# Kernel tuning notes

Hardware: AMD Instinct MI355X
Metric: run time of the kernel (lower is better)

## Reference

```python
import math
import jax, jax.numpy as jnp
from jax import lax


D_MODEL = 2048
BATCH = 1
SEQ = 8192
DEPTH = 4

N_MIXERS = 3
NORM_EPS = 1e-6
D_FF = 5632

SSD_EXPAND = 2
SSD_D_INNER = SSD_EXPAND * D_MODEL
SSD_HEAD_DIM = 64
SSD_N_HEADS = SSD_D_INNER // SSD_HEAD_DIM
SSD_N_GROUPS = 8
SSD_HEADS_PER_GROUP = SSD_N_HEADS // SSD_N_GROUPS
SSD_D_STATE = 128
SSD_CONV = 4
SSD_CHUNK = 128
SSD_CONV_DIM = SSD_D_INNER + 2 * SSD_N_GROUPS * SSD_D_STATE
SSD_IN_DIM = SSD_D_INNER + SSD_CONV_DIM + SSD_N_HEADS
SSD_DT_MIN = 1e-3
SSD_DT_MAX = 1e-1

GLA_N_HEADS = 4
GLA_D_K = D_MODEL // 2
GLA_D_V = D_MODEL
GLA_HEAD_K = GLA_D_K // GLA_N_HEADS
GLA_HEAD_V = GLA_D_V // GLA_N_HEADS
GLA_GATE_RANK = 16
GLA_GATE_TAU = 16.0
GLA_CHUNK = 64
GLA_IN_DIM = 2 * GLA_D_K + 2 * GLA_D_V + GLA_GATE_RANK

SGU_WIDTH = 2 * D_MODEL
SGU_N_GROUPS = 8
SGU_GROUP_DIM = SGU_WIDTH // SGU_N_GROUPS
SGU_CHUNK = 128

N_SSD = len(range(0, DEPTH, N_MIXERS))
N_GLA = len(range(1, DEPTH, N_MIXERS))
N_SGU = len(range(2, DEPTH, N_MIXERS))


def _tril(n):
    return jnp.tril(jnp.ones((n, n), dtype=bool))


def rms_norm(x, w):
    xf = x.astype(jnp.float32)
    xf = xf * lax.rsqrt(jnp.mean(xf * xf, axis=-1, keepdims=True) + NORM_EPS)
    return (xf * w.astype(jnp.float32)).astype(x.dtype)


def grouped_rms_norm(x, w, groups):
    shp = x.shape
    xg = x.astype(jnp.float32).reshape(shp[:-1] + (groups, shp[-1] // groups))
    xg = xg * lax.rsqrt(jnp.mean(xg * xg, axis=-1, keepdims=True) + NORM_EPS)
    return (xg.reshape(shp) * w.astype(jnp.float32)).astype(x.dtype)


def swiglu_ffn(x, w_in, w_out):
    gate, up = jnp.split(x @ w_in, 2, axis=-1)
    return (jax.nn.silu(gate) * up) @ w_out


def causal_depthwise_conv(x, w, b):
    k_width = w.shape[-1]
    seq = x.shape[1]
    xp = jnp.pad(x, ((0, 0), (k_width - 1, 0), (0, 0)))
    y = b
    for k in range(k_width):
        y = y + xp[:, k:k + seq, :] * w[:, k]
    return y


def ssd_mixer(h, w_in, conv_w, conv_b, dt_bias, a_log, d_skip, norm_w, w_out):
    f32 = jnp.float32
    b, l, _ = h.shape
    Q, G, J, P, N = SSD_CHUNK, SSD_N_GROUPS, SSD_HEADS_PER_GROUP, SSD_HEAD_DIM, SSD_D_STATE
    c = l // Q
    z, xbc, dt = jnp.split(h @ w_in, [SSD_D_INNER, SSD_D_INNER + SSD_CONV_DIM], axis=-1)
    xbc = jax.nn.silu(causal_depthwise_conv(xbc, conv_w, conv_b))
    xs, bm, cm = jnp.split(xbc, [SSD_D_INNER, SSD_D_INNER + G * N], axis=-1)
    xs = xs.astype(f32).reshape(b, c, Q, G, J, P)
    bm = bm.astype(f32).reshape(b, c, Q, G, N)
    cm = cm.astype(f32).reshape(b, c, Q, G, N)
    dt = jax.nn.softplus(dt.astype(f32) + dt_bias.astype(f32)).reshape(b, c, Q, G, J)
    a = -jnp.exp(a_log.astype(f32)).reshape(G, J)
    acum = jnp.cumsum((dt * a).transpose(0, 1, 3, 4, 2), axis=-1)
    xdt = xs * dt[..., None]
    seg = acum[..., :, None] - acum[..., None, :]
    decay = jnp.exp(jnp.where(_tril(Q), seg, -jnp.inf))
    cb = jnp.einsum('bctgn,bcsgn->bcgts', cm, bm)
    scores = cb[:, :, :, None] * decay
    y_diag = jnp.einsum('bcgjts,bcsgjp->bctgjp', scores, xdt)
    decay_to_end = jnp.exp(acum[..., -1:] - acum)
    chunk_states = jnp.einsum('bcsgn,bcgjs,bcsgjp->bcgjpn', bm, decay_to_end, xdt)
    chunk_decay = jnp.exp(acum[..., -1])

    def step(state, inp):
        s_c, a_c = inp
        return state * a_c[..., None, None] + s_c, state

    _, prev = lax.scan(step, jnp.zeros((b, G, J, P, N), f32),
                       (jnp.moveaxis(chunk_states, 1, 0), jnp.moveaxis(chunk_decay, 1, 0)))
    prev = jnp.moveaxis(prev, 0, 1)
    y_off = jnp.einsum('bctgn,bcgjpn,bcgjt->bctgjp', cm, prev, jnp.exp(acum))
    y = y_diag + y_off + d_skip.astype(f32).reshape(G, J, 1) * xs
    y = y.reshape(b, l, SSD_D_INNER)
    y = grouped_rms_norm(y * jax.nn.silu(z.astype(f32)), norm_w, SSD_N_GROUPS)
    return y.astype(h.dtype) @ w_out


def gla_mixer(h, w_in, w_gate2, b_gate, norm_w, w_out):
    f32 = jnp.float32
    b, l, _ = h.shape
    H, K, V, Q = GLA_N_HEADS, GLA_HEAD_K, GLA_HEAD_V, GLA_CHUNK
    c = l // Q
    q, k, v, r, g_low = jnp.split(h @ w_in, [GLA_D_K, 2 * GLA_D_K, 2 * GLA_D_K + GLA_D_V,
                                             2 * GLA_D_K + 2 * GLA_D_V], axis=-1)
    log_a = jax.nn.log_sigmoid((g_low @ w_gate2 + b_gate).astype(f32)) / GLA_GATE_TAU

    def heads(t, d):
        return t.astype(f32).reshape(b, c, Q, H, d).transpose(0, 3, 1, 2, 4)

    q = heads(q, K) * (K ** -0.5)
    k = heads(k, K)
    v = heads(v, V)
    bcum = jnp.cumsum(heads(log_a, K), axis=3)
    ref = bcum[:, :, :, Q // 2:Q // 2 + 1, :]
    att = jnp.einsum('bhctk,bhcsk->bhcts', q * jnp.exp(bcum - ref), k * jnp.exp(ref - bcum))
    att = jnp.where(_tril(Q), att, 0.0)
    o_intra = jnp.einsum('bhcts,bhcsv->bhctv', att, v)
    q_in = q * jnp.exp(bcum)
    k_out = k * jnp.exp(bcum[..., -1:, :] - bcum)
    a_end = jnp.exp(bcum[..., -1, :])

    def step(S, inp):
        qc, kc, vc, ac = inp
        o = jnp.einsum('bhtk,bhkv->bhtv', qc, S)
        S = S * ac[..., None] + jnp.einsum('bhsk,bhsv->bhkv', kc, vc)
        return S, o

    xs = (jnp.moveaxis(q_in, 2, 0), jnp.moveaxis(k_out, 2, 0), jnp.moveaxis(v, 2, 0), jnp.moveaxis(a_end, 2, 0))
    _, o_inter = lax.scan(step, jnp.zeros((b, H, K, V), f32), xs)
    o = o_intra + jnp.moveaxis(o_inter, 0, 2)
    o = o.transpose(0, 2, 3, 1, 4).reshape(b, l, H, V)
    o = rms_norm(o, norm_w).reshape(b, l, GLA_D_V) * jax.nn.silu(r.astype(f32))
    return o.astype(h.dtype) @ w_out


def sgu_mixer(h, w_in, b_in, norm_w, w_s, b_s, w_out):
    b, l, _ = h.shape
    c = l // SGU_CHUNK
    zz = jax.nn.gelu(h @ w_in + b_in, approximate=False)
    u, v = jnp.split(zz, 2, axis=-1)
    v = rms_norm(v, norm_w).reshape(b, c, SGU_CHUNK, SGU_N_GROUPS, SGU_GROUP_DIM)
    w_causal = jnp.where(_tril(SGU_CHUNK), w_s, 0.0)
    sv = jnp.einsum('gts,bcsgd->bctgd', w_causal, v) + b_s.T[:, :, None]
    y = u * sv.reshape(b, l, SGU_WIDTH).astype(u.dtype)
    return y @ w_out


def setup_inputs(seed: int = 0) -> dict:
    key = jax.random.key(seed)
    ks = jax.random.split(key, 25)
    f32 = jnp.float32

    def nrm(k, shape, scale):
        return jax.random.normal(k, shape, f32) * scale

    def gain(k, shape):
        return 1.0 + 0.02 * jax.random.normal(k, shape, f32)

    dt = jnp.exp(jax.random.uniform(ks[8], (N_SSD, SSD_N_HEADS), f32,
                                    math.log(SSD_DT_MIN), math.log(SSD_DT_MAX)))
    return {
        'x': jax.random.normal(ks[0], (BATCH, SEQ, D_MODEL), f32),
        'ffn_norm': gain(ks[1], (DEPTH, 2, D_MODEL)),
        'ffn_w_in': nrm(ks[2], (DEPTH, 2, D_MODEL, 2 * D_FF), D_MODEL ** -0.5),
        'ffn_w_out': nrm(ks[3], (DEPTH, 2, D_FF, D_MODEL), D_FF ** -0.5),
        'mix_norm': gain(ks[4], (DEPTH, D_MODEL)),
        'ssd_w_in': nrm(ks[5], (N_SSD, D_MODEL, SSD_IN_DIM), D_MODEL ** -0.5),
        'ssd_conv_w': nrm(ks[6], (N_SSD, SSD_CONV_DIM, SSD_CONV), SSD_CONV ** -0.5),
        'ssd_conv_b': nrm(ks[7], (N_SSD, SSD_CONV_DIM), 0.02),
        'ssd_dt_bias': dt + jnp.log(-jnp.expm1(-dt)),
        'ssd_a_log': jnp.log(jax.random.uniform(ks[9], (N_SSD, SSD_N_HEADS), f32, 1.0, 16.0)),
        'ssd_d': 1.0 + 0.1 * jax.random.normal(ks[10], (N_SSD, SSD_N_HEADS), f32),
        'ssd_norm': gain(ks[11], (N_SSD, SSD_D_INNER)),
        'ssd_w_out': nrm(ks[12], (N_SSD, SSD_D_INNER, D_MODEL), SSD_D_INNER ** -0.5),
        'gla_w_in': nrm(ks[13], (N_GLA, D_MODEL, GLA_IN_DIM), D_MODEL ** -0.5),
        'gla_w_gate2': nrm(ks[14], (N_GLA, GLA_GATE_RANK, GLA_D_K), GLA_GATE_RANK ** -0.5),
        'gla_b_gate': nrm(ks[15], (N_GLA, GLA_D_K), 0.1),
        'gla_norm': gain(ks[16], (N_GLA, GLA_HEAD_V)),
        'gla_w_out': nrm(ks[17], (N_GLA, GLA_D_V, D_MODEL), GLA_D_V ** -0.5),
        'sgu_w_in': nrm(ks[18], (N_SGU, D_MODEL, 2 * SGU_WIDTH), D_MODEL ** -0.5),
        'sgu_b_in': nrm(ks[19], (N_SGU, 2 * SGU_WIDTH), 0.02),
        'sgu_norm': gain(ks[20], (N_SGU, SGU_WIDTH)),
        'sgu_w_s': nrm(ks[21], (N_SGU, SGU_N_GROUPS, SGU_CHUNK, SGU_CHUNK), SGU_CHUNK ** -0.5),
        'sgu_b_s': 1.0 + 0.1 * jax.random.normal(ks[22], (N_SGU, SGU_N_GROUPS, SGU_CHUNK), f32),
        'sgu_w_out': nrm(ks[23], (N_SGU, SGU_WIDTH, D_MODEL), SGU_WIDTH ** -0.5),
        'final_norm': gain(ks[24], (D_MODEL,)),
    }


def reference(x, ffn_norm, ffn_w_in, ffn_w_out, mix_norm,
              ssd_w_in, ssd_conv_w, ssd_conv_b, ssd_dt_bias, ssd_a_log, ssd_d, ssd_norm, ssd_w_out,
              gla_w_in, gla_w_gate2, gla_b_gate, gla_norm, gla_w_out,
              sgu_w_in, sgu_b_in, sgu_norm, sgu_w_s, sgu_b_s, sgu_w_out,
              final_norm):
    h = x
    for i in range(DEPTH):
        h = h + 0.5 * swiglu_ffn(rms_norm(h, ffn_norm[i, 0]), ffn_w_in[i, 0], ffn_w_out[i, 0])
        hn = rms_norm(h, mix_norm[i])
        kind, j = i % N_MIXERS, i // N_MIXERS
        if kind == 0:
            m = ssd_mixer(hn, ssd_w_in[j], ssd_conv_w[j], ssd_conv_b[j], ssd_dt_bias[j],
                          ssd_a_log[j], ssd_d[j], ssd_norm[j], ssd_w_out[j])
        elif kind == 1:
            m = gla_mixer(hn, gla_w_in[j], gla_w_gate2[j], gla_b_gate[j], gla_norm[j], gla_w_out[j])
        else:
            m = sgu_mixer(hn, sgu_w_in[j], sgu_b_in[j], sgu_norm[j], sgu_w_s[j], sgu_b_s[j], sgu_w_out[j])
        h = h + m
        h = h + 0.5 * swiglu_ffn(rms_norm(h, ffn_norm[i, 1]), ffn_w_in[i, 1], ffn_w_out[i, 1])
    return rms_norm(h, final_norm)
```

## Files before the change

kernel.hip:

```cpp
#include <hip/hip_runtime.h>
#include <cstdio>
#include <cstdint>
#ifndef MK_PER_PHASE
#define MK_PER_PHASE 0
#endif
#ifndef PROBE_DUP
#define PROBE_DUP 0
#endif
#undef MK_PER_PHASE
#define MK_PER_PHASE 0
namespace pg8 {
#define PG8_LAS __attribute__((address_space(3)))
typedef unsigned short bf16_t;
typedef short bf16x8 __attribute__((ext_vector_type(8)));
typedef float f32x4 __attribute__((ext_vector_type(4)));
typedef unsigned u32x4 __attribute__((ext_vector_type(4)));
constexpr int BM = 256, BK = 64, HALF = 128, HTB = HALF * BK * 2  , STAGE_BYTES = 8 * HTB, NXCD = 8, WGM = 8;

__host__ __device__ __forceinline__ int lds_byte(int r, int c) { const int st = (r >> 4) * 2 + (c >> 5), rr = r & 15, cc = c & 31, ob = rr * 64 + cc * 2; return st * 1024 + (ob ^ (((ob >> 9) & 1) << 5)); }
__host__ __device__ __forceinline__ void stage_rc(int b, int& R, int& C) { const int st = b / 1024, sb = b % 1024, swz = sb ^ (((sb >> 9) & 1) << 5); R = (st >> 1) * 16 + swz / 64; C = (st & 1) * 32 + (swz % 64) / 2; }
__host__ __device__ __forceinline__ int perm32(int rho) { const int n = rho >> 4, i = rho & 15; return 8 * (i >> 2) + 4 * n + (i & 3); }

struct Unit { int pm, pn; };
struct Gemm { const bf16_t* A; const bf16_t* Bt; int M, N, K; };

struct StaticOrder {
    int nM, nN, nwg, G, c;
    __host__ __device__ void init(int M, int N, int G_, int c_) { nM = M / BM; nN = N / BM; nwg = nM * nN; G = G_; c = c_; }
    __host__ __device__ bool next(int i, Unit& u) const {
        const long L = (long)i * G + c; if (L >= nwg) return false;
        int wgid = (int)L; { const int q = nwg / NXCD, r = nwg % NXCD, xcd = wgid % NXCD, off = wgid / NXCD; wgid = (xcd < r ? xcd * (q + 1) : r * (q + 1) + (xcd - r) * q) + off; }
        const int nig = WGM * nN, gid = wgid / nig, fm = gid * WGM, gsz = (nM - fm) < WGM ? (nM - fm) : WGM;
        u.pm = fm + ((wgid % nig) % gsz); u.pn = (wgid % nig) / gsz; return true;
    }
    __device__ __forceinline__ void a_ready(const Unit&) const {}
    __device__ __forceinline__ void done(const Unit&) const {}
};
__device__ __forceinline__ unsigned cvt_pk_bf16(float lo, float hi) { unsigned r; asm volatile("v_cvt_pk_bf16_f32 %0, %1, %2" : "=v"(r) : "v"(lo), "v"(hi)); return r; }
typedef float f32x2 __attribute__((ext_vector_type(2)));
__device__ __forceinline__ f32x2 gelu_pk(f32x2 v) {
    const f32x2 av = __builtin_elementwise_abs(v), d = av * 0.2316418882f + 1.0f;
    f32x2 t; t.x = __builtin_amdgcn_rcpf(d.x); t.y = __builtin_amdgcn_rcpf(d.y);
    f32x2 q = t * 0.5307027145f + (-0.7265760135f); q = q * t + 0.7107068705f; q = q * t + (-0.142248368f); q = q * t + 0.127414796f; q = q * t;
    const f32x2 s = (v * v) * (-0.72134752044f);
    f32x2 e; e.x = __builtin_amdgcn_exp2f(s.x); e.y = __builtin_amdgcn_exp2f(s.y);
    const f32x2 m = v * (q * e), r = v - m;
    f32x2 o; o.x = v.x < 0.f ? m.x : r.x; o.y = v.y < 0.f ? m.y : r.y; return o;
}
__device__ __forceinline__ float silu_f(float x) { return x / (1.0f + __expf(-x)); }
__device__ __forceinline__ u32x4 pack8(const f32x4 v0, const f32x4 v1) { u32x4 w; w.x = cvt_pk_bf16(v0[0], v0[1]); w.y = cvt_pk_bf16(v0[2], v0[3]); w.z = cvt_pk_bf16(v1[0], v1[1]); w.w = cvt_pk_bf16(v1[2], v1[3]); return w; }

struct EpiSwiGLU {
    static constexpr bool PERM = true, AFTER_DRAIN = false;
    bf16_t* O; int ldc;
    __device__ __forceinline__ void operator()(const f32x4 (&acc)[2][2][4][2], const Unit& u, int wr, int wc, int fr, int fq) const {
        const int row0 = u.pm * BM + wr * 64 + fr, col0 = u.pn * HALF + wc * 32 + 8 * fq;
#pragma unroll
        for (int ai = 0; ai < 2; ++ai)
#pragma unroll
            for (int m = 0; m < 4; ++m) { bf16_t* rowp = O + (size_t)(row0 + ai * HALF + m * 16) * ldc + col0;
                f32x4 o0, o1;
#pragma unroll
                for (int i = 0; i < 4; ++i) { o0[i] = silu_f(acc[ai][0][m][0][i]) * acc[ai][1][m][0][i]; o1[i] = silu_f(acc[ai][0][m][1][i]) * acc[ai][1][m][1][i]; }
                *(u32x4*)rowp = pack8(o0, o1); }
    }
};
struct EpiResid {
    static constexpr bool PERM = false, AFTER_DRAIN = false;
    float* H; int ldc; float scale;
    __device__ __forceinline__ void operator()(const f32x4 (&acc)[2][2][4][2], const Unit& u, int wr, int wc, int fr, int fq) const {
        const int row0 = u.pm * BM + wr * 64 + fr, col0 = u.pn * BM + wc * 32 + 4 * fq;
#pragma unroll
        for (int ai = 0; ai < 2; ++ai)
#pragma unroll
            for (int m = 0; m < 4; ++m) { float* rowp = H + (size_t)(row0 + ai * HALF + m * 16) * ldc + col0;
#pragma unroll
                for (int bj = 0; bj < 2; ++bj)
#pragma unroll
                    for (int n = 0; n < 2; ++n) { f32x4* p = (f32x4*)(rowp + bj * HALF + n * 16); *p = *p + acc[ai][bj][m][n] * scale; } }
    }
};
struct EpiBf16X {
    static constexpr bool PERM = true, AFTER_DRAIN = false;
    bf16_t* O; int ldc; const float* bias; int npn_main; float* X; int nx;
    __device__ __forceinline__ void operator()(const f32x4 (&acc)[2][2][4][2], const Unit& u, int wr, int wc, int fr, int fq) const {
        const int row0 = u.pm * BM + wr * 64 + fr;
        if (u.pn < npn_main) {
            const int col0 = u.pn * BM + wc * 32 + 8 * fq;
            f32x4 bv[2][2];
#pragma unroll
            for (int bj = 0; bj < 2; ++bj)
#pragma unroll
                for (int n = 0; n < 2; ++n) bv[bj][n] = bias ? *(const f32x4*)(bias + col0 + bj * HALF + 4 * n) : (f32x4){0.f, 0.f, 0.f, 0.f};
#pragma unroll
            for (int ai = 0; ai < 2; ++ai)
#pragma unroll
                for (int m = 0; m < 4; ++m) { bf16_t* rowp = O + (size_t)(row0 + ai * HALF + m * 16) * ldc + col0;
#pragma unroll
                    for (int bj = 0; bj < 2; ++bj) { f32x4 v0 = acc[ai][bj][m][0] + bv[bj][0], v1 = acc[ai][bj][m][1] + bv[bj][1];
                        if (bias) { f32x2 a = gelu_pk((f32x2){v0[0], v0[1]}), b = gelu_pk((f32x2){v0[2], v0[3]}), c = gelu_pk((f32x2){v1[0], v1[1]}), d = gelu_pk((f32x2){v1[2], v1[3]});
                            v0 = (f32x4){a.x, a.y, b.x, b.y}; v1 = (f32x4){c.x, c.y, d.x, d.y}; }
                        *(u32x4*)(rowp + bj * HALF) = pack8(v0, v1); } }
        } else {
            const int c0 = wc * 32 + 8 * fq;
            if (c0 < nx) {
#pragma unroll
                for (int ai = 0; ai < 2; ++ai)
#pragma unroll
                    for (int m = 0; m < 4; ++m) { float* rowp = X + (size_t)(row0 + ai * HALF + m * 16) * nx + c0;
                        *(f32x4*)rowp = acc[ai][0][m][0]; *(f32x4*)(rowp + 4) = acc[ai][0][m][1]; }
            }
        }
    }
};
template <class Epi, class Sched, bool ALIGN_EPI = false, bool SP2 = false>
__device__ __forceinline__ void gemm_phase(PG8_LAS unsigned char* lds, const Gemm g, const Sched& S, const Epi& E) {
    int tid_ = threadIdx.x; asm volatile("" : "+v"(tid_));
    const int tid = tid_, wid = __builtin_amdgcn_readfirstlane(tid >> 6), lane = tid & 63, wr = wid >> 2, wc = wid & 3, fr = lane & 15, fq = lane >> 4;
    const int K = g.K, nt = K / BK;
    unsigned voffA[2], voffB[2];
#pragma unroll
    for (int i = 0; i < 2; ++i) { int R, C; stage_rc(tid * 16 + i * 8192, R, C); const int Rb = Epi::PERM ? ((R & ~31) + perm32(R & 31)) : R;
        voffA[i] = (unsigned)(R * K + C) * 2u; voffB[i] = (unsigned)(Rb * K + C) * 2u; }
    const size_t kstep = (size_t)(BK * 2);
    const size_t hstep = (size_t)HALF * K * 2;
    const size_t tstep = 2 * hstep;
    const unsigned ldsw = (unsigned)wid * 1024u;
    const int aoff = lds_byte(wr * 64 + fr, fq * 8), boff = lds_byte(wc * 32 + fr, fq * 8);
#define PG8_SA(b, h) (((b) * 2 + (h)) * HTB)
#define PG8_SB(b, h) ((4 + (b) * 2 + (h)) * HTB)
#define PG8_STAGE(bufoff, gbase, voff) do { _Pragma("unroll") for (int _i = 0; _i < 2; ++_i) \
        __builtin_amdgcn_global_load_lds((const unsigned*)((const char*)(gbase) + (voff)[_i]), (PG8_LAS unsigned*)(lds + (bufoff) + ldsw + _i * 8192), 16, 0, 0); } while (0)
#define PG8_LDA(dst, b, h) do { _Pragma("unroll") for (int m = 0; m < 4; ++m) _Pragma("unroll") for (int k = 0; k < 2; ++k) dst[m][k] = *(const PG8_LAS bf16x8*)(lds + PG8_SA(b, h) + aoff + m * 2048 + k * 1024); } while (0)
#define PG8_LDB(dst, b, h) do { _Pragma("unroll") for (int n = 0; n < 2; ++n) _Pragma("unroll") for (int k = 0; k < 2; ++k) dst[n][k] = *(const PG8_LAS bf16x8*)(lds + PG8_SB(b, h) + boff + n * 2048 + k * 1024); } while (0)
#define PG8_MMA(ai, bj, At, Bt) do { __builtin_amdgcn_s_setprio(1); _Pragma("unroll") for (int m = 0; m < 4; ++m) _Pragma("unroll") for (int n = 0; n < 2; ++n) _Pragma("unroll") for (int k = 0; k < 2; ++k) \
        acc[ai][bj][m][n] = __builtin_amdgcn_mfma_f32_16x16x32_bf16(Bt[n][k], At[m][k], acc[ai][bj][m][n], 0, 0, 0); __builtin_amdgcn_s_setprio(0); } while (0)
#define PG8_WAIT_V(n) asm volatile("s_waitcnt vmcnt(" #n ")" ::: "memory")
#define PG8_WAIT_L(n) asm volatile("s_waitcnt lgkmcnt(" #n ")" ::: "memory")
#define PG8_BAR __builtin_amdgcn_s_barrier()
#define PG8_SCHED __builtin_amdgcn_sched_barrier(0)
    Unit cur, nxt; int ui = 0;
    if (!S.next(0, cur)) return;
    f32x4 acc[2][2][4][2];
#pragma unroll
    for (int a = 0; a < 2; ++a)
#pragma unroll
        for (int b = 0; b < 2; ++b)
#pragma unroll
            for (int m = 0; m < 4; ++m)
#pragma unroll
                for (int n = 0; n < 2; ++n) acc[a][b][m][n] = (f32x4){0.f, 0.f, 0.f, 0.f};
    bf16x8 At[4][2], B0[2][2], B1[2][2];
    const char* cA = (const char*)g.A + (size_t)cur.pm * tstep; const char* cB = (const char*)g.Bt + (size_t)cur.pn * tstep;
    S.a_ready(cur);
    if constexpr (SP2) {
        PG8_STAGE(PG8_SB(0, 0), cB, voffB); PG8_STAGE(PG8_SB(0, 1), cB + hstep, voffB); PG8_STAGE(PG8_SA(0, 0), cA, voffA); PG8_STAGE(PG8_SA(0, 1), cA + hstep, voffA);
        if (wr == 1) PG8_BAR;
        PG8_WAIT_V(2); PG8_BAR;
        PG8_STAGE(PG8_SB(1, 0), cB + kstep, voffB); PG8_STAGE(PG8_SA(1, 0), cA + kstep, voffA); PG8_STAGE(PG8_SB(1, 1), cB + hstep + kstep, voffB);
        PG8_WAIT_V(6); PG8_BAR;
    } else {
        PG8_STAGE(PG8_SB(0, 0), cB, voffB); PG8_STAGE(PG8_SA(0, 0), cA, voffA); PG8_STAGE(PG8_SB(0, 1), cB + hstep, voffB); PG8_STAGE(PG8_SA(0, 1), cA + hstep, voffA);
        if (wr == 1) PG8_BAR;
        PG8_WAIT_V(4); PG8_BAR;
        PG8_STAGE(PG8_SB(1, 0), cB + kstep, voffB); PG8_STAGE(PG8_SA(1, 0), cA + kstep, voffA); PG8_STAGE(PG8_SB(1, 1), cB + hstep + kstep, voffB);
        PG8_WAIT_V(6); PG8_BAR;
    }
    for (;;) {
        const bool has_next = S.next(ui + 1, nxt);
        const char* nA = has_next ? (const char*)g.A + (size_t)nxt.pm * tstep : cA; const char* nB = has_next ? (const char*)g.Bt + (size_t)nxt.pn * tstep : cB;
        for (int t = 0; t < nt; t += 2) {
            const bool last = (t == nt - 2);
            const char* a1 = cA + (size_t)(t + 1) * kstep;
            const char* a2 = last ? nA : cA + (size_t)(t + 2) * kstep; const char* b2 = last ? nB : cB + (size_t)(t + 2) * kstep;
            const char* a3 = a2 + kstep; const char* b3 = b2 + kstep;
            if (last && has_next) S.a_ready(nxt);
            if constexpr (SP2) {
            PG8_LDB(B0, 0, 0); PG8_LDB(B1, 0, 1); PG8_SCHED; PG8_LDA(At, 0, 0); PG8_STAGE(PG8_SA(1, 1), a1 + hstep, voffA);
            PG8_WAIT_V(8); PG8_WAIT_L(0); PG8_BAR; PG8_MMA(0, 0, At, B0); PG8_MMA(0, 1, At, B1); PG8_BAR; PG8_SCHED;
            PG8_LDA(At, 0, 1); PG8_STAGE(PG8_SB(0, 0), b2, voffB); PG8_STAGE(PG8_SB(0, 1), b2 + hstep, voffB); PG8_STAGE(PG8_SA(0, 0), a2, voffA);
            PG8_WAIT_V(8); PG8_WAIT_L(0); PG8_BAR; PG8_MMA(1, 0, At, B0); PG8_MMA(1, 1, At, B1); PG8_BAR; PG8_SCHED;
            PG8_LDB(B0, 1, 0); PG8_LDB(B1, 1, 1); PG8_SCHED; PG8_LDA(At, 1, 0); PG8_STAGE(PG8_SA(0, 1), a2 + hstep, voffA);
            PG8_WAIT_V(8); PG8_WAIT_L(0); PG8_BAR; PG8_MMA(0, 0, At, B0); PG8_MMA(0, 1, At, B1); PG8_BAR; PG8_SCHED;
            PG8_LDA(At, 1, 1); PG8_STAGE(PG8_SB(1, 0), b3, voffB); PG8_STAGE(PG8_SB(1, 1), b3 + hstep, voffB); PG8_STAGE(PG8_SA(1, 0), a3, voffA);
            PG8_WAIT_V(8); PG8_WAIT_L(0); PG8_BAR; PG8_MMA(1, 0, At, B0); PG8_MMA(1, 1, At, B1); PG8_BAR; PG8_SCHED;
            } else {
            PG8_LDB(B0, 0, 0); PG8_SCHED; PG8_LDA(At, 0, 0); PG8_STAGE(PG8_SA(1, 1), a1 + hstep, voffA);
            PG8_WAIT_L(8); PG8_BAR; PG8_WAIT_L(0); PG8_MMA(0, 0, At, B0); PG8_BAR; PG8_SCHED;
            PG8_LDB(B1, 0, 1); PG8_STAGE(PG8_SB(0, 0), b2, voffB);
            PG8_BAR; PG8_WAIT_L(0); PG8_MMA(0, 1, At, B1); PG8_BAR;
            PG8_LDA(At, 0, 1); PG8_STAGE(PG8_SA(0, 0), a2, voffA);
            PG8_BAR; PG8_WAIT_L(0); PG8_MMA(1, 0, At, B0); PG8_BAR; PG8_SCHED;
            PG8_STAGE(PG8_SB(0, 1), b2 + hstep, voffB);
            PG8_WAIT_V(6); PG8_BAR; PG8_MMA(1, 1, At, B1); PG8_BAR;
            PG8_LDB(B0, 1, 0); PG8_SCHED; PG8_LDA(At, 1, 0); PG8_STAGE(PG8_SA(0, 1), a2 + hstep, voffA);
            PG8_WAIT_L(8); PG8_BAR; PG8_WAIT_L(0); PG8_MMA(0, 0, At, B0); PG8_BAR; PG8_SCHED;
            PG8_LDB(B1, 1, 1); PG8_STAGE(PG8_SB(1, 0), b3, voffB);
            PG8_BAR; PG8_WAIT_L(0); PG8_MMA(0, 1, At, B1); PG8_BAR;
            PG8_LDA(At, 1, 1); PG8_STAGE(PG8_SA(1, 0), a3, voffA);
            PG8_BAR; PG8_WAIT_L(0); PG8_MMA(1, 0, At, B0); PG8_BAR; PG8_SCHED;
            PG8_STAGE(PG8_SB(1, 1), b3 + hstep, voffB);
            PG8_WAIT_V(6); PG8_BAR; PG8_MMA(1, 1, At, B1); PG8_BAR;
            }
        }
        if constexpr (ALIGN_EPI) { if (wr == 0) PG8_BAR; }
        if constexpr (!Epi::AFTER_DRAIN) { E(acc, cur, wr, wc, fr, fq); S.done(cur); }
        if (!has_next) break;
#pragma unroll
        for (int a = 0; a < 2; ++a)
#pragma unroll
            for (int b = 0; b < 2; ++b)
#pragma unroll
                for (int m = 0; m < 4; ++m)
#pragma unroll
                    for (int n = 0; n < 2; ++n) acc[a][b][m][n] = (f32x4){0.f, 0.f, 0.f, 0.f};
        cur = nxt; cA = nA; cB = nB; ++ui;
        if constexpr (ALIGN_EPI) { if (wr == 1) PG8_BAR; }
    }
    PG8_WAIT_V(0);
    if constexpr (!ALIGN_EPI) { if (wr == 0) PG8_BAR; }
    PG8_BAR;
    if constexpr (Epi::AFTER_DRAIN) { E.fused(acc, cur, wr, wc, fr, fq, lds, wid, lane); S.done(cur); }
#undef PG8_SA
#undef PG8_SB
#undef PG8_STAGE
#undef PG8_LDA
#undef PG8_LDB
#undef PG8_MMA
#undef PG8_WAIT_V
#undef PG8_WAIT_L
#undef PG8_BAR
#undef PG8_SCHED
}
}
constexpr int SEQ = 8192, DM = 2048, DFF = 5632, DEPTH = 4, NWAVES = 8;
constexpr float EPS = 1e-6f;
constexpr int S_DI = 4096, S_NH = 64, S_P = 64, S_G = 8, S_N = 128, S_CONVD = 6144, S_IN = 10304, S_INP = 10496, S_ZX = 10240;
constexpr int G_H = 4, G_DK = 1024, G_DV = 2048, G_HK = 256, G_HV = 512, G_R = 16, G_IN = 6160, G_INP = 6400, G_QKVR = 6144;
constexpr int U_W = 4096, U_G = 8, U_GD = 512, U_Q = 128;

constexpr size_t MiB = 1u << 20;
constexpr size_t WS_CTL = 0, CTL_ZERO_BYTES = 1 * MiB;
constexpr size_t SZ_FFN_IN = (size_t)2 * DFF * DM * 2, SZ_FFN_OUT = (size_t)DM * DFF * 2;
constexpr size_t SZ_SSD_IN = (size_t)S_INP * DM * 2, SZ_SSD_OUT = (size_t)DM * S_DI * 2;
constexpr size_t WS_W_FFN_IN = 1 * MiB;
constexpr size_t WS_W_FFN_OUT = WS_W_FFN_IN + 8 * SZ_FFN_IN;
constexpr size_t WS_W_SSD_IN = WS_W_FFN_OUT + 8 * SZ_FFN_OUT;
constexpr size_t WS_W_SSD_OUT = WS_W_SSD_IN + 2 * SZ_SSD_IN;
constexpr size_t WS_W_GLA_IN = WS_W_SSD_OUT + 2 * SZ_SSD_OUT;
constexpr size_t WS_W_GLA_OUT = WS_W_GLA_IN + (size_t)G_INP * DM * 2;
constexpr size_t WS_W_SGU_IN = WS_W_GLA_OUT + (size_t)DM * G_DV * 2;
constexpr size_t WS_W_SGU_OUT = WS_W_SGU_IN + (size_t)2 * U_W * DM * 2;
constexpr size_t WS_W_END = WS_W_SGU_OUT + (size_t)DM * U_W * 2;
constexpr size_t WS_H = (WS_W_END + MiB - 1) / MiB * MiB;
constexpr size_t WS_HN = WS_H + (size_t)SEQ * DM * 4;
constexpr size_t WS_BIG = WS_HN + (size_t)SEQ * DM * 2;
constexpr size_t WS_MIX = WS_BIG + (size_t)SEQ * S_ZX * 2;
constexpr size_t WS_SCR = WS_MIX + (size_t)SEQ * 4096 * 2;
constexpr size_t WS_SCR_BYTES = 512 * MiB;
constexpr size_t WS_END = WS_SCR + WS_SCR_BYTES;
static_assert(WS_H % 256 == 0 && WS_W_SSD_IN % 256 == 0 && WS_W_GLA_IN % 256 == 0, "alignment");
constexpr size_t SC_XC = 0;
constexpr size_t SC_DTR = SC_XC + (size_t)SEQ * S_CONVD * 2;
constexpr size_t SC_DT = SC_DTR + (size_t)SEQ * 64 * 4;
constexpr size_t SC_ST = SC_DT + (size_t)SEQ * 64 * 4;
constexpr size_t SC_PV = SC_ST + (size_t)64 * 64 * 64 * 128 * 4;
constexpr size_t SC_CD = SC_PV + (size_t)64 * 64 * 64 * 128 * 2;
constexpr size_t SC_SSD_END = SC_CD + 64 * 64 * 4;
constexpr size_t SC_GL = 0;
constexpr size_t SC_BC = SC_GL + (size_t)SEQ * 16 * 4;
constexpr size_t SC_KV = SC_BC + (size_t)SEQ * 1024 * 4;
constexpr size_t SC_SP = SC_KV + (size_t)128 * 4 * 512 * 256 * 4;
constexpr size_t SC_GLA_END = SC_SP + (size_t)128 * 4 * 512 * 256 * 2;
constexpr size_t SC_RS = 0;
static_assert(SC_SSD_END <= WS_SCR_BYTES && SC_GLA_END <= WS_SCR_BYTES, "scratch map");
constexpr int CW_BAR = 4096;

constexpr int RING_OFF = 0, RING_BYTES = 131072;
constexpr int LDS_BYTES = 163840;
constexpr int LDSCTL_OFF = LDS_BYTES - 1024, MISC_OFF = LDSCTL_OFF + 320;

#define GAS __attribute__((address_space(1)))
#define LAS __attribute__((address_space(3)))
typedef unsigned short bf16;
typedef unsigned v4u __attribute__((ext_vector_type(4)));
typedef unsigned v2u __attribute__((ext_vector_type(2)));
typedef float f32x4 __attribute__((ext_vector_type(4)));
#define LDS_WAIT() asm volatile("s_waitcnt lgkmcnt(0)" ::: "memory")
__device__ __forceinline__ unsigned f2bf(float f) { unsigned u = __builtin_bit_cast(unsigned, f); return (u + 0x7fffu + ((u >> 16) & 1u)) >> 16; }
__device__ __forceinline__ unsigned pk2(float lo, float hi) { return f2bf(lo) | (f2bf(hi) << 16); }
__device__ __forceinline__ float bf_lo(unsigned w) { return __builtin_bit_cast(float, w << 16); }
__device__ __forceinline__ float bf_hi(unsigned w) { return __builtin_bit_cast(float, w & 0xffff0000u); }
__device__ __forceinline__ float bf2f(bf16 b) { return __builtin_bit_cast(float, (unsigned)b << 16); }
__device__ __forceinline__ float silu(float x) { return x / (1.0f + __expf(-x)); }
__device__ __forceinline__ float softplus(float x) { return x > 20.f ? x : log1pf(__expf(x)); }
__device__ __forceinline__ float wave_sum(float v) {
#pragma unroll
    for (int o = 1; o < 64; o <<= 1) v += __shfl_xor(v, o);
    return v;
}
#define XB_TMO      128
#define XB_XCNT(j)  (256  + 64 * (j))
#define XB_XSUB(j)  (1280 + 64 * (j))
#define XB_XGEN(j)  (2304 + 64 * (j))
#define XB_TOP      3328
#define XB_TOPGEN   3392
#define XCD_BAR_WORDS 3456
#define XB_SPIN_CAP (1u << 18)

__device__ __forceinline__ unsigned xb_ld(unsigned* p)              { return __hip_atomic_load(p, __ATOMIC_RELAXED, __HIP_MEMORY_SCOPE_AGENT); }
__device__ __forceinline__ unsigned xb_add(unsigned* p, unsigned v) { return __hip_atomic_fetch_add(p, v, __ATOMIC_RELAXED, __HIP_MEMORY_SCOPE_AGENT); }
__device__ __forceinline__ unsigned xb_xcc_id() { return (unsigned)__builtin_amdgcn_s_getreg((3 << 11) | 20) & 0xFu; }
#define XB_SPIN(cond, bar) do { unsigned _sp = 0; while (cond) { __builtin_amdgcn_s_sleep(1); \
    if ((++_sp & 255u) == 0u) { if (xb_ld(&(bar)[XB_TMO])) break; if (_sp > XB_SPIN_CAP) { atomicAdd(&(bar)[XB_TMO], 1u); break; } } } } while (0)

struct XcdBarrier {
    unsigned* bar; unsigned x;
    volatile LAS unsigned* st;
};

__device__ __forceinline__ XcdBarrier xcd_barrier_post(unsigned* bar, volatile LAS unsigned* st) {
    XcdBarrier b; b.bar = bar; b.x = xb_xcc_id(); b.st = st;
    if (threadIdx.x == 0) (void)xb_add(&bar[XB_XCNT(b.x)], 1u);
    return b;
}
__device__ __forceinline__ void xcd_barrier_complete(unsigned* bar, unsigned x, unsigned& nloc, unsigned& nx) {
    const unsigned G = gridDim.x * gridDim.y * gridDim.z;
    unsigned sum, cnt, mine, sp = 0u;
    for (;;) {
        sum = 0u; cnt = 0u; mine = 0u;
#pragma unroll
        for (unsigned j = 0; j < 16; ++j) { const unsigned c = xb_ld(&bar[XB_XCNT(j)]); sum += c; cnt += (c > 0u) ? 1u : 0u; mine = (j == x) ? c : mine; }
        if (sum == G) break;
        __builtin_amdgcn_s_sleep(1);
        if ((++sp & 255u) == 0u) { if (xb_ld(&bar[XB_TMO])) break; if (sp > XB_SPIN_CAP) { atomicAdd(&bar[XB_TMO], 1u); break; } }
    }
    nloc = mine > 0u ? mine : 1u; nx = cnt > 0u ? cnt : 1u;
}

__device__ __forceinline__ void xcd_barrier(const XcdBarrier& b) {
    asm volatile("s_waitcnt vmcnt(0)" ::: "memory");
    __syncthreads();
    if (threadIdx.x == 0) {
        unsigned* bar = b.bar;
        __builtin_amdgcn_s_waitcnt(0);
        unsigned nloc = b.st[0], nx = b.st[1];
        if (nloc == 0u) { xcd_barrier_complete(bar, b.x, nloc, nx); b.st[0] = nloc; b.st[1] = nx; }
        const unsigned old = xb_add(&bar[XB_XSUB(b.x)], 1u);
        const unsigned gen = old / nloc;
        if (old + 1u == (gen + 1u) * nloc) {
            __builtin_amdgcn_fence(__ATOMIC_RELEASE, "agent");
            asm volatile("s_waitcnt vmcnt(0)" ::: "memory");
            const unsigned og = xb_add(&bar[XB_TOP], 1u);
            const unsigned tg = og / nx;
            if (og + 1u == (tg + 1u) * nx) xb_add(&bar[XB_TOPGEN], 1u);
            else XB_SPIN(xb_ld(&bar[XB_TOPGEN]) == tg, bar);
            __builtin_amdgcn_fence(__ATOMIC_ACQUIRE, "agent");
            xb_add(&bar[XB_XGEN(b.x)], 1u);
            asm volatile("s_waitcnt vmcnt(0)" ::: "memory");
        } else {
            XB_SPIN(xb_ld(&bar[XB_XGEN(b.x)]) == gen, bar);
            __builtin_amdgcn_fence(__ATOMIC_ACQUIRE, "agent");
            asm volatile("s_waitcnt vmcnt(0)" ::: "memory");
        }
    }
    __syncthreads();
}

struct Ctx { int tid, lane, wave, G, vcu, gw, NGW, gtid, NT; };

__device__ __forceinline__ void tr_load(f32x4 (&v)[8], const float* W, int Nsrc, int n0, int k0, int lane) {
    const int n = n0 + 4 * (lane & 7); const bool ok = n < Nsrc; const float* p = W + (size_t)(k0 + 8 * (lane >> 3)) * Nsrc + n;
#pragma unroll
    for (int r = 0; r < 8; ++r) v[r] = ok ? *(const f32x4*)(p + (size_t)r * Nsrc) : (f32x4){0.f, 0.f, 0.f, 0.f};
}
__device__ __forceinline__ void tr_store(const f32x4 (&v)[8], bf16* WT, int K, int d0, int k0, int lane) {
    bf16* q = WT + (size_t)(d0 + 4 * (lane & 7)) * K + k0 + 8 * (lane >> 3);
#pragma unroll
    for (int j = 0; j < 4; ++j) { v4u o; o.x = pk2(v[0][j], v[1][j]); o.y = pk2(v[2][j], v[3][j]); o.z = pk2(v[4][j], v[5][j]); o.w = pk2(v[6][j], v[7][j]); *(v4u*)(q + (size_t)j * K) = o; }
}
template <int MODE> __device__ __forceinline__ int tr_src_col(int d0) { if (MODE == 1) { const int pn = d0 >> 8, bj = (d0 >> 7) & 1, j0 = d0 & 127; return bj * DFF + 128 * pn + j0; } return d0; }
template <int MODE> __device__ __forceinline__ void convert_matrix(const Ctx& c, const float* W, int K, int Nsrc, int Ndst, bf16* WT) {
    const int nblk = Ndst / 32, nitems = (K / 64) * nblk;
    constexpr int U = 4;
    for (int it0 = c.gw; it0 < nitems; it0 += U * c.NGW) {
        f32x4 v[U][8];
#pragma unroll
        for (int u = 0; u < U; ++u) { const int it = it0 + u * c.NGW; if (it < nitems) { const int kb = it / nblk, nb = it % nblk; tr_load(v[u], W, Nsrc, tr_src_col<MODE>(32 * nb), 64 * kb, c.lane); } }
#pragma unroll
        for (int u = 0; u < U; ++u) { const int it = it0 + u * c.NGW; if (it < nitems) { const int kb = it / nblk, nb = it % nblk; tr_store(v[u], WT, K, 32 * nb, 64 * kb, c.lane); } }
    }
}

template <bool OUT_BF16> __device__ __forceinline__ void rmsnorm_rows(const Ctx& c, const float* X, const float* gain, void* out) {
    for (int m = c.gw; m < SEQ; m += c.NGW) {
        const f32x4* xr = (const f32x4*)(X + (size_t)m * DM) + c.lane;
        f32x4 v[8]; float s = 0.f;
#pragma unroll
        for (int j = 0; j < 8; ++j) { v[j] = xr[64 * j]; s += (v[j].x * v[j].x + v[j].y * v[j].y) + (v[j].z * v[j].z + v[j].w * v[j].w); }
        const float rs = rsqrtf(wave_sum(s) * (1.f / DM) + EPS);
        const f32x4* gr = (const f32x4*)gain + c.lane;
#pragma unroll
        for (int j = 0; j < 8; ++j) { const f32x4 g = gr[64 * j]; const f32x4 o = v[j] * rs * g;
            if (OUT_BF16) { v2u w; w.x = pk2(o.x, o.y); w.y = pk2(o.z, o.w); *((v2u*)((bf16*)out + (size_t)m * DM) + c.lane + 64 * j) = w; }
            else *((f32x4*)((float*)out + (size_t)m * DM) + c.lane + 64 * j) = o; }
    }
}

__device__ __forceinline__ void ssd_conv_dt(const Ctx& c, const bf16* ZX, const float* cw, const float* cb, const float* DTR, const float* dtb, bf16* XC, float* DT) {
    constexpr int NV = S_CONVD / 8, RB = 8;
    for (int it = c.gtid; it < (SEQ / RB) * NV; it += c.NT) {
        const int tb = (it / NV) * RB, ch = (it % NV) * 8;
        f32x4 w[8]; float bias[8];
#pragma unroll
        for (int j = 0; j < 8; ++j) { w[j] = *(const f32x4*)(cw + (size_t)(ch + j) * 4); bias[j] = cb[ch + j]; }
        v4u x[RB + 3];
#pragma unroll
        for (int r = 0; r < RB + 3; ++r) { const int ts = tb - 3 + r; x[r] = (ts >= 0) ? *(const v4u*)(ZX + (size_t)ts * S_ZX + S_DI + ch) : (v4u){0u, 0u, 0u, 0u}; }
#pragma unroll
        for (int r = 0; r < RB; ++r) { float a[8];
#pragma unroll
            for (int j = 0; j < 8; ++j) a[j] = bias[j];
#pragma unroll
            for (int k = 0; k < 4; ++k) { const unsigned xw[4] = {x[r + k].x, x[r + k].y, x[r + k].z, x[r + k].w};
#pragma unroll
                for (int j = 0; j < 4; ++j) { a[2 * j] += bf_lo(xw[j]) * w[2 * j][k]; a[2 * j + 1] += bf_hi(xw[j]) * w[2 * j + 1][k]; } }
            v4u o; o.x = pk2(silu(a[0]), silu(a[1])); o.y = pk2(silu(a[2]), silu(a[3])); o.z = pk2(silu(a[4]), silu(a[5])); o.w = pk2(silu(a[6]), silu(a[7]));
            *(v4u*)(XC + (size_t)(tb + r) * S_CONVD + ch) = o; }
    }
    for (int it = c.gtid; it < SEQ * 64; it += c.NT) DT[it] = softplus(DTR[it] + dtb[it & 63]);
}
__device__ __forceinline__ void ssd_scan_naive(const Ctx& c, const bf16* XC, const bf16* ZX, const float* DT, const float* a_log, const float* dskip, float* YG) {
    for (int item = c.gw; item < S_NH * S_P; item += c.NGW) {
        const int h = item >> 6, p = item & 63, g = h >> 3;
        const float a = -__expf(a_log[h]), Dh = dskip[h];
        float s0 = 0.f, s1 = 0.f;
        const bf16* xcol = XC + h * 64 + p; const bf16* bcol = XC + S_DI + g * S_N + 2 * c.lane; const bf16* ccol = XC + S_DI + S_G * S_N + g * S_N + 2 * c.lane;
        const bf16* zcol = ZX + h * 64 + p; const float* dtp = DT + h;
        for (int t0 = 0; t0 < SEQ; t0 += 8) {
            float dtv[8], xv[8], zv[8]; unsigned bb[8], cc[8];
#pragma unroll
            for (int j = 0; j < 8; ++j) { const size_t t = t0 + j; dtv[j] = dtp[t * 64]; xv[j] = bf2f(xcol[t * S_CONVD]); zv[j] = bf2f(zcol[t * S_ZX]);
                bb[j] = *(const unsigned*)(bcol + t * S_CONVD); cc[j] = *(const unsigned*)(ccol + t * S_CONVD); }
#pragma unroll
            for (int j = 0; j < 8; ++j) { const float dA = __expf(dtv[j] * a), xd = dtv[j] * xv[j];
                s0 = s0 * dA + xd * bf_lo(bb[j]); s1 = s1 * dA + xd * bf_hi(bb[j]);
                const float y = wave_sum(bf_lo(cc[j]) * s0 + bf_hi(cc[j]) * s1) + Dh * xv[j];
                if (c.lane == 0) YG[(size_t)(t0 + j) * S_DI + h * 64 + p] = y * silu(zv[j]); }
        }
    }
}
__device__ __forceinline__ void ssd_groupnorm(const Ctx& c, const float* YG, const float* nw, bf16* MIX) {
    for (int it = c.gw; it < SEQ * S_G; it += c.NGW) {
        const size_t off = (size_t)it * 512 + 8 * c.lane; const int col = (it & 7) * 512 + 8 * c.lane;
        const f32x4 a = *(const f32x4*)(YG + off), b = *(const f32x4*)(YG + off + 4);
        const float ss = (a.x * a.x + a.y * a.y) + (a.z * a.z + a.w * a.w) + (b.x * b.x + b.y * b.y) + (b.z * b.z + b.w * b.w);
        const float rs = rsqrtf(wave_sum(ss) * (1.f / 512.f) + EPS);
        const f32x4 wa = *(const f32x4*)(nw + col), wb = *(const f32x4*)(nw + col + 4);
        v4u o; o.x = pk2(a.x * rs * wa.x, a.y * rs * wa.y); o.y = pk2(a.z * rs * wa.z, a.w * rs * wa.w); o.z = pk2(b.x * rs * wb.x, b.y * rs * wb.y); o.w = pk2(b.z * rs * wb.z, b.w * rs * wb.w);
        *(v4u*)(MIX + off) = o;
    }
}

__device__ __forceinline__ void gla_gate(const Ctx& c, const float* GL, const float* w2, const float* bg, float* AG) {
    for (int it = c.gtid; it < SEQ * G_DK; it += c.NT) {
        const int t = it >> 10, cc = it & 1023; float x = bg[cc];
#pragma unroll
        for (int r = 0; r < 16; ++r) x += GL[t * 16 + r] * w2[r * G_DK + cc];
        const float ls = -softplus(-x);
        AG[it] = __expf(ls * (1.f / 16.f));
    }
}
__device__ __forceinline__ void gla_scan_naive(const Ctx& c, const bf16* QKVR, const float* AG, float* OG) {
    for (int item = c.gw; item < G_H * G_HV; item += c.NGW) {
        const int h = item >> 9, v = item & 511;
        float S0 = 0.f, S1 = 0.f, S2 = 0.f, S3 = 0.f;
        const float* ap = AG + h * G_HK + 4 * c.lane; const bf16* qp = QKVR + h * G_HK + 4 * c.lane; const bf16* kp = QKVR + G_DK + h * G_HK + 4 * c.lane; const bf16* vp = QKVR + 2 * G_DK + h * G_HV + v;
        for (int t0 = 0; t0 < SEQ; t0 += 4) {
            f32x4 a4[4]; v2u k4[4], q4[4]; float vv[4];
#pragma unroll
            for (int j = 0; j < 4; ++j) { const size_t t = t0 + j; a4[j] = *(const f32x4*)(ap + t * G_DK); k4[j] = *(const v2u*)(kp + t * G_QKVR); q4[j] = *(const v2u*)(qp + t * G_QKVR); vv[j] = bf2f(vp[t * G_QKVR]); }
#pragma unroll
            for (int j = 0; j < 4; ++j) {
                S0 = S0 * a4[j].x + bf_lo(k4[j].x) * vv[j]; S1 = S1 * a4[j].y + bf_hi(k4[j].x) * vv[j]; S2 = S2 * a4[j].z + bf_lo(k4[j].y) * vv[j]; S3 = S3 * a4[j].w + bf_hi(k4[j].y) * vv[j];
                const float o = wave_sum((bf_lo(q4[j].x) * S0 + bf_hi(q4[j].x) * S1) + (bf_lo(q4[j].y) * S2 + bf_hi(q4[j].y) * S3)) * (1.f / 16.f);
                if (c.lane == 0) OG[(size_t)(t0 + j) * G_DV + h * G_HV + v] = o; }
        }
    }
}
__device__ __forceinline__ void gla_outnorm(const Ctx& c, const float* OG, const bf16* QKVR, const float* nw, bf16* MIX) {
    for (int it = c.gw; it < SEQ * G_H; it += c.NGW) {
        const int t = it >> 2, h = it & 3; const size_t off = (size_t)it * 512 + 8 * c.lane;
        const f32x4 a = *(const f32x4*)(OG + off), b = *(const f32x4*)(OG + off + 4);
        const float ss = (a.x * a.x + a.y * a.y) + (a.z * a.z + a.w * a.w) + (b.x * b.x + b.y * b.y) + (b.z * b.z + b.w * b.w);
        const float rs = rsqrtf(wave_sum(ss) * (1.f / 512.f) + EPS);
        const f32x4 wa = *(const f32x4*)(nw + 8 * c.lane), wb = *(const f32x4*)(nw + 8 * c.lane + 4);
        const v4u r = *(const v4u*)(QKVR + (size_t)t * G_QKVR + 2 * G_DK + G_DV + h * G_HV + 8 * c.lane);
        v4u o; o.x = pk2(a.x * rs * wa.x * silu(bf_lo(r.x)), a.y * rs * wa.y * silu(bf_hi(r.x))); o.y = pk2(a.z * rs * wa.z * silu(bf_lo(r.y)), a.w * rs * wa.w * silu(bf_hi(r.y)));
        o.z = pk2(b.x * rs * wb.x * silu(bf_lo(r.z)), b.y * rs * wb.y * silu(bf_hi(r.z))); o.w = pk2(b.z * rs * wb.z * silu(bf_lo(r.w)), b.w * rs * wb.w * silu(bf_hi(r.w)));
        *(v4u*)(MIX + off) = o;
    }
}

__device__ __forceinline__ void sgu_rstd(const Ctx& c, const bf16* ZZ, float* RS) {
    for (int t = c.gw; t < SEQ; t += c.NGW) {
        const v4u* p = (const v4u*)(ZZ + (size_t)t * 8192 + U_W) + c.lane; float s = 0.f;
#pragma unroll
        for (int j = 0; j < 8; ++j) { const v4u x = p[64 * j]; const unsigned w[4] = {x.x, x.y, x.z, x.w};
#pragma unroll
            for (int i = 0; i < 4; ++i) { const float lo = bf_lo(w[i]), hi = bf_hi(w[i]); s += lo * lo + hi * hi; } }
        s = wave_sum(s);
        if (c.lane == 0) RS[t] = rsqrtf(s * (1.f / U_W) + EPS);
    }
}
__device__ __forceinline__ void sgu_mix_naive(const Ctx& c, const bf16* ZZ, const float* RS, const float* WS, const float* BS, const float* nw, bf16* MIX) {
    for (int it = c.gw; it < SEQ * U_G; it += c.NGW) {
        const int g = it & 7, t = it >> 3, c0 = t & ~127, tt = t & 127;
        float acc[8];
#pragma unroll
        for (int j = 0; j < 8; ++j) acc[j] = 0.f;
        const float* wrow = WS + (size_t)g * 16384 + tt * 128;
        for (int s = 0; s <= tt; ++s) { const float w = wrow[s] * RS[c0 + s];
            const v4u x = *(const v4u*)(ZZ + (size_t)(c0 + s) * 8192 + U_W + g * 512 + 8 * c.lane); const unsigned xw[4] = {x.x, x.y, x.z, x.w};
#pragma unroll
            for (int j = 0; j < 4; ++j) { acc[2 * j] += w * bf_lo(xw[j]); acc[2 * j + 1] += w * bf_hi(xw[j]); } }
        const v4u uu = *(const v4u*)(ZZ + (size_t)t * 8192 + g * 512 + 8 * c.lane); const unsigned uw[4] = {uu.x, uu.y, uu.z, uu.w};
        const float b = BS[g * 128 + tt]; const float* nwp = nw + g * 512 + 8 * c.lane;
        v4u o; unsigned ow[4];
#pragma unroll
        for (int j = 0; j < 4; ++j) ow[j] = pk2(bf_lo(uw[j]) * (acc[2 * j] * nwp[2 * j] + b), bf_hi(uw[j]) * (acc[2 * j + 1] * nwp[2 * j + 1] + b));
        o.x = ow[0]; o.y = ow[1]; o.z = ow[2]; o.w = ow[3];
        *(v4u*)(MIX + (size_t)t * U_W + g * 512 + 8 * c.lane) = o;
    }
}
typedef short bf16x8 __attribute__((ext_vector_type(8)));
typedef short s16x4 __attribute__((ext_vector_type(4)));
#define MFMA16(a, b, c) __builtin_amdgcn_mfma_f32_16x16x32_bf16((a), (b), (c), 0, 0, 0)
__device__ __forceinline__ bf16x8 frag_rm(const LAS unsigned char* base, int pitch, int r0, int k0, int lane) {
    return *(const LAS bf16x8*)(base + (r0 + (lane & 15)) * pitch + (k0 + 8 * (lane >> 4)) * 2);
}
__device__ __forceinline__ bf16x8 frag_tr(const LAS unsigned char* base, int pitch, int k0, int c0, int lane) {
    const int g = lane >> 4, q = (lane & 15) >> 2, p = lane & 3;
    const LAS unsigned char* a = base + (k0 + 8 * g + q) * pitch + (c0 + 4 * p) * 2;
    const s16x4 lo = __builtin_amdgcn_ds_read_tr16_b64_v4i16((LAS s16x4*)a);
    const s16x4 hi = __builtin_amdgcn_ds_read_tr16_b64_v4i16((LAS s16x4*)(a + 4 * pitch));
    return (bf16x8){lo[0], lo[1], lo[2], lo[3], hi[0], hi[1], hi[2], hi[3]};
}
__device__ __forceinline__ bf16x8 frag_gl(const bf16* T, size_t ld, int c0, int k0, int lane) {
    return *(const bf16x8*)(T + (size_t)(c0 + (lane & 15)) * ld + k0 + 8 * (lane >> 4));
}
constexpr int QT_PITCH = 144, QT_BYTES = 32 * QT_PITCH;
__device__ __forceinline__ void stage_qtile(LAS unsigned char* xt, const bf16* src, size_t ld, int lane) {
    v4u x[4];
#pragma unroll
    for (int i = 0; i < 4; ++i) x[i] = *(const v4u*)(src + (size_t)((lane >> 3) + 8 * i) * ld + 8 * (lane & 7));
#pragma unroll
    for (int i = 0; i < 4; ++i) *(LAS v4u*)(xt + ((lane >> 3) + 8 * i) * QT_PITCH + 16 * (lane & 7)) = x[i];
}

__device__ __forceinline__ int opaque_v(int x) { asm volatile("" : "+v"(x)); return x; }

__device__ __forceinline__ void sgu_mix(const Ctx& c_, LAS unsigned char* lds, const bf16* ZZ, const float* RS, const float* WS, const float* BS, const float* nw, bf16* MIX) {
    constexpr int WP = 272;
    LAS unsigned char* Wt = lds; LAS unsigned char* xt = lds + 128 * WP + c_.wave * QT_BYTES;
    for (int unit = c_.vcu; unit < (SEQ / U_Q) * U_G; unit += c_.G) {
        const int g = unit & 7, t0 = (unit >> 3) * U_Q;
        Ctx c = c_; c.lane = opaque_v(c_.lane); c.tid = opaque_v(c_.tid);
        for (int it = c.tid; it < 128 * 16; it += NWAVES * 64) {
            const int t = it >> 4, s8 = (it & 15) * 8;
            const f32x4 w0 = *(const f32x4*)(WS + (size_t)g * 16384 + t * 128 + s8), w1 = *(const f32x4*)(WS + (size_t)g * 16384 + t * 128 + s8 + 4);
            const f32x4 r0 = *(const f32x4*)(RS + t0 + s8), r1 = *(const f32x4*)(RS + t0 + s8 + 4);
            float v[8] = {w0.x * r0.x, w0.y * r0.y, w0.z * r0.z, w0.w * r0.w, w1.x * r1.x, w1.y * r1.y, w1.z * r1.z, w1.w * r1.w};
#pragma unroll
            for (int j = 0; j < 8; ++j) v[j] = (s8 + j <= t) ? v[j] : 0.f;
            v4u o; o.x = pk2(v[0], v[1]); o.y = pk2(v[2], v[3]); o.z = pk2(v[4], v[5]); o.w = pk2(v[6], v[7]);
            *(LAS v4u*)(Wt + t * WP + s8 * 2) = o;
        }
        __syncthreads();
        const int d0 = g * U_GD + c.wave * 64;
        f32x4 acc[8][4];
#pragma unroll
        for (int a = 0; a < 8; ++a)
#pragma unroll
            for (int b = 0; b < 4; ++b) acc[a][b] = (f32x4){0.f, 0.f, 0.f, 0.f};
#pragma unroll
        for (int ks = 0; ks < 4; ++ks) {
            stage_qtile(xt, ZZ + (size_t)(t0 + 32 * ks) * (2 * U_W) + U_W + d0, 2 * U_W, c.lane);
            bf16x8 bfr[4];
#pragma unroll
            for (int dt = 0; dt < 4; ++dt) bfr[dt] = frag_tr(xt, QT_PITCH, 0, 16 * dt, c.lane);
#pragma unroll
            for (int tt = 2 * ks; tt < 8; ++tt) {
                const bf16x8 a = frag_rm(Wt, WP, 16 * tt, 32 * ks, c.lane);
#pragma unroll
                for (int dt = 0; dt < 4; ++dt) acc[tt][dt] = MFMA16(a, bfr[dt], acc[tt][dt]);
            }
        }
        const int gq = c.lane >> 4, r = c.lane & 15;
#pragma unroll
        for (int tt = 0; tt < 8; ++tt)
#pragma unroll
            for (int i = 0; i < 4; ++i) { const int tl = 16 * tt + 4 * gq + i; const size_t t = t0 + tl; const float b = BS[g * 128 + tl];
#pragma unroll
                for (int dt = 0; dt < 4; ++dt) { const int col = d0 + 16 * dt + r;
                    const float u = bf2f(ZZ[t * (2 * U_W) + col]);
                    MIX[t * U_W + col] = (bf16)f2bf(u * (acc[tt][dt][i] * nw[col] + b)); } }
        __syncthreads();
    }
}
__device__ __forceinline__ float wave_incl_scan(float x, int lane) {
#pragma unroll
    for (int o = 1; o < 64; o <<= 1) { const float n = __shfl_up(x, o); if (lane >= o) x += n; }
    return x;
}
__device__ __forceinline__ float ssd_dt_acum(const float* DT, const float* a_log, int t0, int h, int lane, LAS float* AC, LAS float* DTL) {
    const float a = -__expf(a_log[h]);
    const float d0 = DT[(size_t)(t0 + 2 * lane) * 64 + h], d1 = DT[(size_t)(t0 + 2 * lane + 1) * 64 + h];
    const float e0 = d0 * a, e1 = d1 * a;
    const float incl = wave_incl_scan(e0 + e1, lane);
    AC[2 * lane] = incl - e1; AC[2 * lane + 1] = incl; DTL[2 * lane] = d0; DTL[2 * lane + 1] = d1;
    return __shfl(incl, 63);
}
constexpr int SS_TP = 272, SS_TILE = 128 * SS_TP;

__device__ __forceinline__ void ssd_states(const Ctx& c_, LAS unsigned char* lds, const bf16* XC, const float* DT, const float* a_log, float* ST, float* CD) {
    LAS unsigned char* Bt = lds; LAS unsigned char* xt = lds + SS_TILE + c_.wave * QT_BYTES;
    LAS float* AC = (LAS float*)(lds + SS_TILE + 8 * QT_BYTES + c_.wave * 1024); LAS float* DTL = AC + 128;
    for (int unit = c_.vcu; unit < (SEQ / 128) * S_G; unit += c_.G) {
        Ctx c = c_; c.lane = opaque_v(c_.lane); c.tid = opaque_v(c_.tid);
        const int g = unit & 7, cc = unit >> 3, t0 = cc * 128, h = g * 8 + c.wave;
        for (int it = c.tid; it < 128 * 16; it += NWAVES * 64) { const int row = it >> 4, ch = it & 15;
            *(LAS v4u*)(Bt + row * SS_TP + ch * 16) = *(const v4u*)(XC + (size_t)(t0 + row) * S_CONVD + S_DI + g * S_N + ch * 8); }
        const float aend = ssd_dt_acum(DT, a_log, t0, h, c.lane, AC, DTL);
        if (c.lane == 0) CD[cc * 64 + h] = __expf(aend);
        __syncthreads();
        f32x4 acc[4][8];
#pragma unroll
        for (int a = 0; a < 4; ++a)
#pragma unroll
            for (int b = 0; b < 8; ++b) acc[a][b] = (f32x4){0.f, 0.f, 0.f, 0.f};
#pragma unroll
        for (int ks = 0; ks < 4; ++ks) {
            {
                v4u x[4];
#pragma unroll
                for (int i = 0; i < 4; ++i) x[i] = *(const v4u*)(XC + (size_t)(t0 + 32 * ks + (c.lane >> 3) + 8 * i) * S_CONVD + h * 64 + 8 * (c.lane & 7));
#pragma unroll
                for (int i = 0; i < 4; ++i) { const int s = 32 * ks + (c.lane >> 3) + 8 * i; const float w = DTL[s] * __expf(aend - AC[s]);
                    v4u o; o.x = pk2(bf_lo(x[i].x) * w, bf_hi(x[i].x) * w); o.y = pk2(bf_lo(x[i].y) * w, bf_hi(x[i].y) * w); o.z = pk2(bf_lo(x[i].z) * w, bf_hi(x[i].z) * w); o.w = pk2(bf_lo(x[i].w) * w, bf_hi(x[i].w) * w);
                    *(LAS v4u*)(xt + ((c.lane >> 3) + 8 * i) * QT_PITCH + 16 * (c.lane & 7)) = o; }
            }
            bf16x8 afr[4];
#pragma unroll
            for (int pt = 0; pt < 4; ++pt) afr[pt] = frag_tr(xt, QT_PITCH, 0, 16 * pt, c.lane);
#pragma unroll
            for (int nt = 0; nt < 8; ++nt) { const bf16x8 b = frag_tr(Bt, SS_TP, 32 * ks, 16 * nt, c.lane);
#pragma unroll
                for (int pt = 0; pt < 4; ++pt) acc[pt][nt] = MFMA16(afr[pt], b, acc[pt][nt]); }
        }
        float* stb = ST + ((size_t)(cc * 64 + h) * 64) * 128;
        const int gq = c.lane >> 4, r = c.lane & 15;
#pragma unroll
        for (int pt = 0; pt < 4; ++pt)
#pragma unroll
            for (int i = 0; i < 4; ++i)
#pragma unroll
                for (int nt = 0; nt < 8; ++nt) { stb[(16 * pt + 4 * gq + i) * 128 + 16 * nt + r] = acc[pt][nt][i]; if (nt == 7) asm volatile("" ::: "memory"); }
        __syncthreads();
    }
}
__device__ __forceinline__ void ssd_chunk_scan(const Ctx& c, const float* ST, const float* CD, bf16* PV) {
    constexpr int NV = 64 * 64 * 128 / 4, CS = 64 * 64 * 128;
    for (int idx = c.gtid; idx < NV; idx += c.NT) {
        const int h = idx >> 11; f32x4 st = (f32x4){0.f, 0.f, 0.f, 0.f};
        for (int c0 = 0; c0 < 64; c0 += 8) {
            f32x4 s[8]; float d[8];
#pragma unroll
            for (int j = 0; j < 8; ++j) { s[j] = *(const f32x4*)(ST + (size_t)(c0 + j) * CS + (size_t)idx * 4); d[j] = CD[(c0 + j) * 64 + h]; }
#pragma unroll
            for (int j = 0; j < 8; ++j) { v2u o; o.x = pk2(st.x, st.y); o.y = pk2(st.z, st.w); *(v2u*)(PV + (size_t)(c0 + j) * CS + (size_t)idx * 4) = o; st = st * d[j] + s[j]; }
        }
    }
}
__device__ __forceinline__ void ssd_out(const Ctx& c_, LAS unsigned char* lds, const bf16* XC, const bf16* ZX, const float* DT, const float* a_log, const float* dskip, const bf16* PV, const float* nw, bf16* MIX) {
    LAS unsigned char* Ct = lds; LAS unsigned char* Bt = lds + SS_TILE; LAS unsigned char* xt = lds + 2 * SS_TILE + c_.wave * QT_BYTES;
    LAS float* AC = (LAS float*)(lds + 2 * SS_TILE + 8 * QT_BYTES + c_.wave * 1024); LAS float* DTL = AC + 128;
    LAS float* RSS = (LAS float*)(lds + 2 * SS_TILE + 8 * QT_BYTES + 8 * 1024);
    for (int unit = c_.vcu; unit < (SEQ / 128) * S_G; unit += c_.G) {
        Ctx c = c_; c.lane = opaque_v(c_.lane); c.tid = opaque_v(c_.tid);
        const int gq = c.lane >> 4, r = c.lane & 15;
        const int g = unit & 7, cc = unit >> 3, t0 = cc * 128, h = g * 8 + c.wave;
        for (int it = c.tid; it < 128 * 16; it += NWAVES * 64) { const int row = it >> 4, ch = it & 15; const bf16* src = XC + (size_t)(t0 + row) * S_CONVD + S_DI + g * S_N + ch * 8;
            *(LAS v4u*)(Bt + row * SS_TP + ch * 16) = *(const v4u*)src; *(LAS v4u*)(Ct + row * SS_TP + ch * 16) = *(const v4u*)(src + S_G * S_N); }
        (void)ssd_dt_acum(DT, a_log, t0, h, c.lane, AC, DTL);
        const float Dh = dskip[h];
        __syncthreads();
        {
            f32x4 cb[8];
#pragma unroll
            for (int st = 0; st < 8; ++st) cb[st] = (f32x4){0.f, 0.f, 0.f, 0.f};
#pragma unroll
            for (int ks = 0; ks < 4; ++ks) { const bf16x8 a = frag_rm(Ct, SS_TP, 16 * c.wave, 32 * ks, c.lane);
#pragma unroll
                for (int st = 0; st < 8; ++st) if (st <= c.wave) { const bf16x8 b = frag_rm(Bt, SS_TP, 16 * st, 32 * ks, c.lane); cb[st] = MFMA16(a, b, cb[st]); } }
            __syncthreads();
#pragma unroll
            for (int st = 0; st < 8; ++st) if (st <= c.wave) {
#pragma unroll
                for (int i = 0; i < 4; ++i) *(LAS bf16*)(Bt + (16 * c.wave + 4 * gq + i) * SS_TP + (16 * st + r) * 2) = (bf16)f2bf(cb[st][i]); }
            __syncthreads();
        }
#pragma unroll 1
        for (int hb = 0; hb < 2; ++hb) {
        Ctx c = c_; c.lane = opaque_v(c_.lane);
        const int gq = c.lane >> 4, r = c.lane & 15;
        f32x4 acc[4][4];
#pragma unroll
        for (int a = 0; a < 4; ++a)
#pragma unroll
            for (int b = 0; b < 4; ++b) acc[a][b] = (f32x4){0.f, 0.f, 0.f, 0.f};
        {
            const bf16* pvb = PV + ((size_t)(cc * 64 + h) * 64) * 128;
#pragma unroll
            for (int ks = 0; ks < 4; ++ks) { bf16x8 bfr[4];
#pragma unroll
                for (int pt = 0; pt < 4; ++pt) bfr[pt] = frag_gl(pvb, 128, 16 * pt, 32 * ks, c.lane);
#pragma unroll
                for (int tl = 0; tl < 4; ++tl) { const bf16x8 a = frag_rm(Ct, SS_TP, 64 * hb + 16 * tl, 32 * ks, c.lane);
#pragma unroll
                    for (int pt = 0; pt < 4; ++pt) acc[tl][pt] = MFMA16(a, bfr[pt], acc[tl][pt]); } }
#pragma unroll
            for (int tl = 0; tl < 4; ++tl)
#pragma unroll
                for (int i = 0; i < 4; ++i) { const float e = __expf(AC[64 * hb + 16 * tl + 4 * gq + i]);
#pragma unroll
                    for (int pt = 0; pt < 4; ++pt) acc[tl][pt][i] *= e; }
        }
#pragma unroll
        for (int ks = 0; ks < 4; ++ks) if (ks < 2 * hb + 2) {
            stage_qtile(xt, XC + (size_t)(t0 + 32 * ks) * S_CONVD + h * 64, S_CONVD, c.lane);
            bf16x8 bfr[4];
#pragma unroll
            for (int pt = 0; pt < 4; ++pt) bfr[pt] = frag_tr(xt, QT_PITCH, 0, 16 * pt, c.lane);
            float acs[8], dts[8];
#pragma unroll
            for (int j = 0; j < 8; ++j) { acs[j] = AC[32 * ks + 8 * gq + j]; dts[j] = DTL[32 * ks + 8 * gq + j]; }
#pragma unroll
            for (int tl = 0; tl < 4; ++tl) if (4 * hb + tl >= 2 * ks) {
                const int trow = 64 * hb + 16 * tl + r; const float act = AC[trow];
                const v4u cw = *(const LAS v4u*)(Bt + trow * SS_TP + (32 * ks + 8 * gq) * 2);
                const float cbv[8] = {bf_lo(cw.x), bf_hi(cw.x), bf_lo(cw.y), bf_hi(cw.y), bf_lo(cw.z), bf_hi(cw.z), bf_lo(cw.w), bf_hi(cw.w)};
                float v[8];
#pragma unroll
                for (int j = 0; j < 8; ++j) { const int sj = 32 * ks + 8 * gq + j; float x = cbv[j] * __expf(act - acs[j]) * dts[j]; x = (sj <= trow) ? x : 0.f; v[j] = (sj == trow) ? x + Dh : x; }
                v4u aw; aw.x = pk2(v[0], v[1]); aw.y = pk2(v[2], v[3]); aw.z = pk2(v[4], v[5]); aw.w = pk2(v[6], v[7]);
                const bf16x8 a = __builtin_bit_cast(bf16x8, aw);
#pragma unroll
                for (int pt = 0; pt < 4; ++pt) acc[tl][pt] = MFMA16(a, bfr[pt], acc[tl][pt]);
            }
        }
#pragma unroll
        for (int tl = 0; tl < 4; ++tl)
#pragma unroll
            for (int i = 0; i < 4; ++i) { const int tr = 64 * hb + 16 * tl + 4 * gq + i; float ssq = 0.f;
#pragma unroll
                for (int pt = 0; pt < 4; ++pt) { const float z = bf2f(ZX[(size_t)(t0 + tr) * S_ZX + h * 64 + 16 * pt + r]); const float v = acc[tl][pt][i] * silu(z); acc[tl][pt][i] = v; ssq += v * v; }
                ssq += __shfl_xor(ssq, 1); ssq += __shfl_xor(ssq, 2); ssq += __shfl_xor(ssq, 4); ssq += __shfl_xor(ssq, 8);
                if (r == 0) RSS[c.wave * 128 + tr] = ssq; }
        __syncthreads();
#pragma unroll
        for (int tl = 0; tl < 4; ++tl)
#pragma unroll
            for (int i = 0; i < 4; ++i) { const int tr = 64 * hb + 16 * tl + 4 * gq + i; float tot = 0.f;
#pragma unroll
                for (int w = 0; w < 8; ++w) tot += RSS[w * 128 + tr];
                const float rs = rsqrtf(tot * (1.f / 512.f) + EPS);
#pragma unroll
                for (int pt = 0; pt < 4; ++pt) { const int col = h * 64 + 16 * pt + r; MIX[(size_t)(t0 + tr) * S_DI + col] = (bf16)f2bf(acc[tl][pt][i] * rs * nw[col]); } }
        }
        __syncthreads();
    }
}
__device__ __forceinline__ void gla_bcum(const Ctx& c, const float* GL, const float* w2, const float* bg, float* BC) {
    for (int idx = c.gtid; idx < (SEQ / 64) * G_DK; idx += c.NT) {
        const int cc = idx >> 10, col = idx & 1023; float w[16];
#pragma unroll
        for (int r = 0; r < 16; ++r) w[r] = w2[r * G_DK + col];
        const float b = bg[col]; float acc = 0.f;
        for (int t = 0; t < 64; ++t) { const f32x4* gp = (const f32x4*)(GL + (size_t)(cc * 64 + t) * 16); const f32x4 g0 = gp[0], g1 = gp[1], g2 = gp[2], g3 = gp[3];
            float x = b;
            x += g0.x * w[0] + g0.y * w[1] + g0.z * w[2] + g0.w * w[3]; x += g1.x * w[4] + g1.y * w[5] + g1.z * w[6] + g1.w * w[7];
            x += g2.x * w[8] + g2.y * w[9] + g2.z * w[10] + g2.w * w[11]; x += g3.x * w[12] + g3.y * w[13] + g3.z * w[14] + g3.w * w[15];
            acc += -softplus(-x) * (1.f / 16.f);
            BC[(size_t)(cc * 64 + t) * G_DK + col] = acc; }
    }
}
constexpr int GK_P = 528, GK_TILE = 64 * GK_P;
constexpr int GV_P = 144, GV_TILE = 64 * GV_P;
__device__ __forceinline__ v4u scale8(const v4u x, const f32x4 e0, const f32x4 e1) {
    v4u o; o.x = pk2(bf_lo(x.x) * e0.x, bf_hi(x.x) * e0.y); o.y = pk2(bf_lo(x.y) * e0.z, bf_hi(x.y) * e0.w); o.z = pk2(bf_lo(x.z) * e1.x, bf_hi(x.z) * e1.y); o.w = pk2(bf_lo(x.w) * e1.z, bf_hi(x.w) * e1.w); return o;
}
__device__ __forceinline__ f32x4 exp4(const f32x4 a) { return (f32x4){__expf(a.x), __expf(a.y), __expf(a.z), __expf(a.w)}; }
__device__ __forceinline__ void gla_states(const Ctx& c_, LAS unsigned char* lds, const bf16* QKVR, const float* BC, float* KV) {
    LAS unsigned char* Kt = lds; LAS unsigned char* vt = lds + GK_TILE + c_.wave * GV_TILE;
    for (int unit = c_.vcu; unit < (SEQ / 64) * G_H; unit += c_.G) {
        Ctx c = c_; c.lane = opaque_v(c_.lane); c.tid = opaque_v(c_.tid);
        const int h = unit & 3, cc = unit >> 2, t0 = cc * 64;
        for (int it = c.tid; it < 64 * 32; it += NWAVES * 64) { const int s = it >> 5, ch = it & 31;
            const v4u x = *(const v4u*)(QKVR + (size_t)(t0 + s) * G_QKVR + G_DK + h * G_HK + 8 * ch);
            const float* bs = BC + (size_t)(t0 + s) * G_DK + h * G_HK + 8 * ch; const float* be = BC + (size_t)(t0 + 63) * G_DK + h * G_HK + 8 * ch;
            const f32x4 e0 = exp4(*(const f32x4*)be - *(const f32x4*)bs), e1 = exp4(*(const f32x4*)(be + 4) - *(const f32x4*)(bs + 4));
            *(LAS v4u*)(Kt + s * GK_P + ch * 16) = scale8(x, e0, e1); }
        { const bf16* vsrc = QKVR + (size_t)t0 * G_QKVR + 2 * G_DK + h * G_HV + c.wave * 64;
          stage_qtile(vt, vsrc, G_QKVR, c.lane); stage_qtile(vt + 32 * GV_P, vsrc + (size_t)32 * G_QKVR, G_QKVR, c.lane); }
        __syncthreads();
#pragma unroll 1
        for (int kh = 0; kh < 2; ++kh) {
            const int lane = opaque_v(c.lane), gq = lane >> 4, r = lane & 15;
            f32x4 acc[4][8];
#pragma unroll
            for (int a = 0; a < 4; ++a)
#pragma unroll
                for (int b = 0; b < 8; ++b) acc[a][b] = (f32x4){0.f, 0.f, 0.f, 0.f};
#pragma unroll
            for (int ks = 0; ks < 2; ++ks) { bf16x8 afr[4];
#pragma unroll
                for (int v4 = 0; v4 < 4; ++v4) afr[v4] = frag_tr(vt, GV_P, 32 * ks, 16 * v4, lane);
#pragma unroll
                for (int kt = 0; kt < 8; ++kt) { const bf16x8 b = frag_tr(Kt, GK_P, 32 * ks, 128 * kh + 16 * kt, lane);
#pragma unroll
                    for (int v4 = 0; v4 < 4; ++v4) acc[v4][kt] = MFMA16(afr[v4], b, acc[v4][kt]); } }
            float* kvb = KV + ((size_t)(cc * 4 + h) * G_HV + c.wave * 64) * G_HK + 128 * kh;
#pragma unroll
            for (int v4 = 0; v4 < 4; ++v4)
#pragma unroll
                for (int i = 0; i < 4; ++i)
#pragma unroll
                    for (int kt = 0; kt < 8; ++kt) kvb[(size_t)(16 * v4 + 4 * gq + i) * G_HK + 16 * kt + r] = acc[v4][kt][i];
        }
        __syncthreads();
    }
}
__device__ __forceinline__ void gla_chunk_scan(const Ctx& c, const float* KV, const float* BC, bf16* SP) {
    constexpr int NV = G_H * G_HV * G_HK / 4, CS = G_H * G_HV * G_HK;
    for (int idx = c.gtid; idx < NV; idx += c.NT) {
        const int h = idx >> 15, k = (idx & 63) * 4; f32x4 st = (f32x4){0.f, 0.f, 0.f, 0.f};
        for (int c0 = 0; c0 < SEQ / 64; c0 += 8) {
            f32x4 s[8], d[8];
#pragma unroll
            for (int j = 0; j < 8; ++j) { s[j] = *(const f32x4*)(KV + (size_t)(c0 + j) * CS + (size_t)idx * 4); d[j] = *(const f32x4*)(BC + (size_t)((c0 + j) * 64 + 63) * G_DK + h * G_HK + k); }
#pragma unroll
            for (int j = 0; j < 8; ++j) { v2u o; o.x = pk2(st.x, st.y); o.y = pk2(st.z, st.w); *(v2u*)(SP + (size_t)(c0 + j) * CS + (size_t)idx * 4) = o; st = st * exp4(d[j]) + s[j]; }
        }
    }
}
__device__ __forceinline__ void gla_out(const Ctx& c_, LAS unsigned char* lds, const bf16* QKVR, const float* BC, const bf16* SP, const float* nw, bf16* MIX) {
    LAS unsigned char* Qt = lds; LAS unsigned char* Kt = lds + GK_TILE; LAS unsigned char* At = lds + 2 * GK_TILE; LAS unsigned char* vt = lds + 2 * GK_TILE + GV_TILE + c_.wave * GV_TILE;
    LAS float* RSS = (LAS float*)(lds + 2 * GK_TILE + 9 * GV_TILE);
    for (int unit = c_.vcu; unit < (SEQ / 64) * G_H; unit += c_.G) {
        Ctx c = c_; c.lane = opaque_v(c_.lane); c.tid = opaque_v(c_.tid);
        const int gq = c.lane >> 4, r = c.lane & 15;
        const int h = unit & 3, cc = unit >> 2, t0 = cc * 64;
        for (int it = c.tid; it < 64 * 32; it += NWAVES * 64) { const int s = it >> 5, ch = it & 31;
            const bf16* qp = QKVR + (size_t)(t0 + s) * G_QKVR + h * G_HK + 8 * ch;
            const v4u xq = *(const v4u*)qp, xk = *(const v4u*)(qp + G_DK);
            const float* bs = BC + (size_t)(t0 + s) * G_DK + h * G_HK + 8 * ch;
            const f32x4 b0 = *(const f32x4*)bs, b1 = *(const f32x4*)(bs + 4);
            *(LAS v4u*)(Qt + s * GK_P + ch * 16) = scale8(xq, exp4(b0) * (1.f / 16.f), exp4(b1) * (1.f / 16.f));
            *(LAS v4u*)(Kt + s * GK_P + ch * 16) = scale8(xk, exp4(-b0), exp4(-b1)); }
        { const bf16* vsrc = QKVR + (size_t)t0 * G_QKVR + 2 * G_DK + h * G_HV + c.wave * 64;
          stage_qtile(vt, vsrc, G_QKVR, c.lane); stage_qtile(vt + 32 * GV_P, vsrc + (size_t)32 * G_QKVR, G_QKVR, c.lane); }
        __syncthreads();
#pragma unroll 1
        for (int rep = 0; rep < 2; ++rep) {
            const int lane = opaque_v(c.lane), gq2 = lane >> 4, r2 = lane & 15;
            const int id = c.wave + 8 * rep, tt = id >> 2, st = id & 3;
            f32x4 a4 = (f32x4){0.f, 0.f, 0.f, 0.f};
            if (st <= tt) {
#pragma unroll
                for (int ks = 0; ks < 8; ++ks) a4 = MFMA16(frag_rm(Qt, GK_P, 16 * tt, 32 * ks, lane), frag_rm(Kt, GK_P, 16 * st, 32 * ks, lane), a4);
            }
#pragma unroll
            for (int i = 0; i < 4; ++i) { const int tr = 16 * tt + 4 * gq2 + i, sc = 16 * st + r2; *(LAS bf16*)(At + tr * GV_P + sc * 2) = (bf16)f2bf(sc <= tr ? a4[i] : 0.f); }
        }
        __syncthreads();
        f32x4 acc[4][4];
#pragma unroll
        for (int a = 0; a < 4; ++a)
#pragma unroll
            for (int b = 0; b < 4; ++b) acc[a][b] = (f32x4){0.f, 0.f, 0.f, 0.f};
#pragma unroll
        for (int ks = 0; ks < 2; ++ks) { bf16x8 bfr[4];
#pragma unroll
            for (int v4 = 0; v4 < 4; ++v4) bfr[v4] = frag_tr(vt, GV_P, 32 * ks, 16 * v4, c.lane);
#pragma unroll
            for (int tt = 2 * ks; tt < 4; ++tt) { const bf16x8 a = frag_rm(At, GV_P, 16 * tt, 32 * ks, c.lane);
#pragma unroll
                for (int v4 = 0; v4 < 4; ++v4) acc[tt][v4] = MFMA16(a, bfr[v4], acc[tt][v4]); } }
        { const bf16* spb = SP + ((size_t)(cc * 4 + h) * G_HV + c.wave * 64) * G_HK;
#pragma unroll
          for (int ks = 0; ks < 8; ++ks) { bf16x8 bfr[4];
#pragma unroll
            for (int v4 = 0; v4 < 4; ++v4) bfr[v4] = frag_gl(spb, G_HK, 16 * v4, 32 * ks, c.lane);
#pragma unroll
            for (int tt = 0; tt < 4; ++tt) { const bf16x8 a = frag_rm(Qt, GK_P, 16 * tt, 32 * ks, c.lane);
#pragma unroll
                for (int v4 = 0; v4 < 4; ++v4) acc[tt][v4] = MFMA16(a, bfr[v4], acc[tt][v4]); } } }
#pragma unroll
        for (int tt = 0; tt < 4; ++tt)
#pragma unroll
            for (int i = 0; i < 4; ++i) { float ssq = 0.f;
#pragma unroll
                for (int v4 = 0; v4 < 4; ++v4) ssq += acc[tt][v4][i] * acc[tt][v4][i];
                ssq += __shfl_xor(ssq, 1); ssq += __shfl_xor(ssq, 2); ssq += __shfl_xor(ssq, 4); ssq += __shfl_xor(ssq, 8);
                if (r == 0) RSS[c.wave * 64 + 16 * tt + 4 * gq + i] = ssq; }
        __syncthreads();
#pragma unroll
        for (int tt = 0; tt < 4; ++tt)
#pragma unroll
            for (int i = 0; i < 4; ++i) { const int tr = 16 * tt + 4 * gq + i; float tot = 0.f;
#pragma unroll
                for (int w = 0; w < 8; ++w) tot += RSS[w * 64 + tr];
                const float rs = rsqrtf(tot * (1.f / 512.f) + EPS);
#pragma unroll
                for (int v4 = 0; v4 < 4; ++v4) { const int vc = c.wave * 64 + 16 * v4 + r;
                    const float rg = bf2f(QKVR[(size_t)(t0 + tr) * G_QKVR + 2 * G_DK + G_DV + h * G_HV + vc]);
                    MIX[(size_t)(t0 + tr) * G_DV + h * G_HV + vc] = (bf16)f2bf(acc[tt][v4][i] * rs * nw[vc] * silu(rg)); } }
        __syncthreads();
    }
}
constexpr int NPH = 86, PH_FINAL = 85;
enum { KIND_SSD = 0, KIND_GLA = 1, KIND_SGU = 2, KIND_FFN = 3 };
__host__ __device__ inline int step_kind(int s) { return (s % 3 == 1) ? ((s / 3) % 3) : KIND_FFN; }
__host__ __device__ inline bool slot_used(int k) {
    if (k == 0 || k == PH_FINAL) return true;
    const int s = (k - 1) / 7, j = (k - 1) % 7, kind = step_kind(s);
    if (kind == KIND_FFN) return j <= 1 || j == 6;
    if (kind == KIND_SGU) return j <= 3 || j == 6;
    return true;
}
__device__ __forceinline__ int opaque_idx(int i) { asm volatile("" : "+s"(i)); return i; }
struct Args { const float* in[25]; float* out; unsigned char* ws; int ph_lo, ph_hi; };

__global__ void __launch_bounds__(NWAVES * 64, 2) mk_fwd(Args args) {
    extern __shared__ __attribute__((aligned(16))) unsigned char lds_raw[];
    LAS unsigned char* lds = (LAS unsigned char*)lds_raw;
    volatile LAS unsigned* MISC = (volatile LAS unsigned*)(lds + MISC_OFF);
    Ctx c0; c0.tid = threadIdx.x; c0.lane = c0.tid & 63; c0.wave = __builtin_amdgcn_readfirstlane(c0.tid >> 6);
    c0.G = gridDim.x; { const int bx = blockIdx.x; c0.vcu = (c0.G % 8 == 0) ? (bx % 8) * (c0.G / 8) + bx / 8 : bx; }
    c0.gw = c0.vcu * NWAVES + c0.wave; c0.NGW = c0.G * NWAVES; c0.gtid = c0.vcu * (NWAVES * 64) + c0.tid; c0.NT = c0.G * NWAVES * 64;
    unsigned char* ws = args.ws;
    unsigned* ctl = (unsigned*)(ws + WS_CTL);
    for (int u = c0.tid; u < (LDS_BYTES - LDSCTL_OFF) / 4; u += NWAVES * 64) ((LAS unsigned*)(lds + LDSCTL_OFF))[u] = 0u;
    __syncthreads();
    const int lo = args.ph_lo, hi = args.ph_hi;
    const bool fused = (hi - lo) > 1;
    XcdBarrier bar; bar.bar = ctl + CW_BAR; bar.x = 0; bar.st = nullptr;
    if (fused) bar = xcd_barrier_post(ctl + CW_BAR, MISC + 8);
#define IN(k) (lo <= (k) && (k) < hi)
#define SEAM() do { if (fused) xcd_barrier(bar); } while (0)
#define FRESH() Ctx c = c0; asm volatile("" : "+v"(c.tid), "+v"(c.lane), "+v"(c.gtid)); asm volatile("" : "+s"(c.gw), "+s"(c.NGW), "+s"(c.NT))
#define INP(i) (args.in[opaque_idx(i)])
#define REP(bit) for (int rep_ = 0; rep_ < ((PROBE_DUP >> (bit)) & 1) + 1; ++rep_)

    float* H = (float*)(ws + WS_H); bf16* HN = (bf16*)(ws + WS_HN); bf16* BIG = (bf16*)(ws + WS_BIG); bf16* MIX = (bf16*)(ws + WS_MIX);
    unsigned char* scr = ws + WS_SCR;

    if (IN(0)) REP(0) {
        FRESH();
        for (int i = 0; i < 8; ++i) {
            convert_matrix<1>(c, INP(2) + (size_t)i * DM * 2 * DFF, DM, 2 * DFF, 2 * DFF, (bf16*)(ws + WS_W_FFN_IN + i * SZ_FFN_IN));
            convert_matrix<0>(c, INP(3) + (size_t)i * DFF * DM, DFF, DM, DM, (bf16*)(ws + WS_W_FFN_OUT + i * SZ_FFN_OUT));
        }
        for (int i = 0; i < 2; ++i) {
            convert_matrix<0>(c, INP(5) + (size_t)i * DM * S_IN, DM, S_IN, S_INP, (bf16*)(ws + WS_W_SSD_IN + i * SZ_SSD_IN));
            convert_matrix<0>(c, INP(12) + (size_t)i * S_DI * DM, S_DI, DM, DM, (bf16*)(ws + WS_W_SSD_OUT + i * SZ_SSD_OUT));
        }
        convert_matrix<0>(c, INP(13), DM, G_IN, G_INP, (bf16*)(ws + WS_W_GLA_IN));
        convert_matrix<0>(c, INP(17), G_DV, DM, DM, (bf16*)(ws + WS_W_GLA_OUT));
        convert_matrix<0>(c, INP(18), DM, 2 * U_W, 2 * U_W, (bf16*)(ws + WS_W_SGU_IN));
        convert_matrix<0>(c, INP(23), U_W, DM, DM, (bf16*)(ws + WS_W_SGU_OUT));
        { const f32x4* src = (const f32x4*)INP(0); f32x4* dst = (f32x4*)H;
          for (int i = c.gtid; i < SEQ * DM / 4; i += c.NT) dst[i] = src[i]; }
        SEAM();
    }

    for (int s = 0; s < 3 * DEPTH; ++s) {
        const int base = 1 + 7 * s, layer = s / 3, sub = s % 3, kind = step_kind(s), mj = layer / 3, fi = layer * 2 + (sub >> 1);
        if (IN(base)) REP(1) {
            FRESH();
            const float* gain = (sub == 1) ? INP(4) + (size_t)layer * DM : INP(1) + (size_t)fi * DM;
            rmsnorm_rows<true>(c, H, gain, HN);
            SEAM();
        }
        if (IN(base + 1)) REP(3) {
            if (kind == KIND_FFN) {
                pg8::Gemm g{HN, (const bf16*)(ws + WS_W_FFN_IN + fi * SZ_FFN_IN), SEQ, 2 * DFF, DM}; pg8::StaticOrder S; S.init(SEQ, 2 * DFF, c0.G, (int)blockIdx.x);
                pg8::EpiSwiGLU E{BIG, DFF};
                pg8::gemm_phase<pg8::EpiSwiGLU, pg8::StaticOrder, true, true>(lds + RING_OFF, g, S, E);
            } else {
                const bf16* W = (const bf16*)(ws + (kind == KIND_SSD ? WS_W_SSD_IN + mj * SZ_SSD_IN : kind == KIND_GLA ? WS_W_GLA_IN : WS_W_SGU_IN));
                const int Np = kind == KIND_SSD ? S_INP : kind == KIND_GLA ? G_INP : 2 * U_W, ldo = kind == KIND_SSD ? S_ZX : kind == KIND_GLA ? G_QKVR : 2 * U_W;
                pg8::Gemm g{HN, W, SEQ, Np, DM}; pg8::StaticOrder S; S.init(SEQ, Np, c0.G, (int)blockIdx.x);
                pg8::EpiBf16X E{BIG, ldo, kind == KIND_SGU ? INP(19) : nullptr, ldo / 256, (float*)(scr + (kind == KIND_SSD ? SC_DTR : SC_GL)), kind == KIND_SSD ? 64 : 16};
                pg8::gemm_phase<pg8::EpiBf16X, pg8::StaticOrder, true, true>(lds + RING_OFF, g, S, E);
            }
            SEAM();
        }
        if (kind == KIND_SSD) {
            bf16* XC = (bf16*)(scr + SC_XC); float* DTR = (float*)(scr + SC_DTR); float* DT = (float*)(scr + SC_DT); float* ST = (float*)(scr + SC_ST); bf16* PV = (bf16*)(scr + SC_PV); float* CD = (float*)(scr + SC_CD);
            if (IN(base + 2)) REP(5) { FRESH(); ssd_conv_dt(c, BIG, INP(6) + (size_t)mj * S_CONVD * 4, INP(7) + (size_t)mj * S_CONVD, DTR, INP(8) + mj * 64, XC, DT); SEAM(); }
            if (IN(base + 3)) REP(6) { FRESH(); ssd_states(c, lds, XC, DT, INP(9) + mj * 64, ST, CD); SEAM(); }
            if (IN(base + 4)) REP(7) { FRESH(); ssd_chunk_scan(c, ST, CD, PV); SEAM(); }
            if (IN(base + 5)) REP(8) { FRESH(); ssd_out(c, lds, XC, BIG, DT, INP(9) + mj * 64, INP(10) + mj * 64, PV, INP(11) + (size_t)mj * S_DI, MIX); SEAM(); }
        } else if (kind == KIND_GLA) {
            float* GL = (float*)(scr + SC_GL); float* BC = (float*)(scr + SC_BC); float* KV = (float*)(scr + SC_KV); bf16* SP = (bf16*)(scr + SC_SP);
            if (IN(base + 2)) REP(9) { FRESH(); gla_bcum(c, GL, INP(14), INP(15), BC); SEAM(); }
            if (IN(base + 3)) REP(10) { FRESH(); gla_states(c, lds, BIG, BC, KV); SEAM(); }
            if (IN(base + 4)) REP(11) { FRESH(); gla_chunk_scan(c, KV, BC, SP); SEAM(); }
            if (IN(base + 5)) REP(12) { FRESH(); gla_out(c, lds, BIG, BC, SP, INP(16), MIX); SEAM(); }
        } else if (kind == KIND_SGU) {
            float* RS = (float*)(scr + SC_RS);
            if (IN(base + 2)) REP(13) { FRESH(); sgu_rstd(c, BIG, RS); SEAM(); }
            if (IN(base + 3)) REP(14) { FRESH(); sgu_mix(c, lds, BIG, RS, INP(21), INP(22), INP(20), MIX); SEAM(); }
        }
        if (IN(base + 6)) REP(4) {
            const bf16* A = kind == KIND_FFN ? BIG : MIX;
            const bf16* W = (const bf16*)(ws + (kind == KIND_FFN ? WS_W_FFN_OUT + fi * SZ_FFN_OUT : kind == KIND_SSD ? WS_W_SSD_OUT + mj * SZ_SSD_OUT : kind == KIND_GLA ? WS_W_GLA_OUT : WS_W_SGU_OUT));
            const int K = kind == KIND_FFN ? DFF : kind == KIND_GLA ? G_DV : 4096;
            pg8::Gemm g{A, W, SEQ, DM, K}; pg8::StaticOrder S; S.init(SEQ, DM, c0.G, (int)blockIdx.x);
            pg8::EpiResid E{H, DM, rep_ ? 0.f : (kind == KIND_FFN ? 0.5f : 1.0f)};
            pg8::gemm_phase<pg8::EpiResid, pg8::StaticOrder, true, true>(lds + RING_OFF, g, S, E);
            SEAM();
        }
    }
    if (IN(PH_FINAL)) { FRESH(); rmsnorm_rows<false>(c, H, INP(24), args.out); }
#undef IN
#undef SEAM
#undef FRESH
#undef INP
#undef REP
}

extern "C" void kernel_launch(void* const* d_in, const int* in_sizes, int n_in, void* d_out, int out_size, void* d_ws, size_t ws_size, hipStream_t stream) {
    static int grid = 0;
    if (grid == 0) {
        if (n_in != 25 || out_size != SEQ * DM || ws_size < WS_END) { fprintf(stderr, "kernel_launch: unexpected problem (n_in %d, out %d, ws %zu < %zu)\n", n_in, out_size, ws_size, (size_t)WS_END); grid = -1; return; }
        int dev = 0, cus = 0, per_cu = 0;
        if (hipGetDevice(&dev) != hipSuccess || hipDeviceGetAttribute(&cus, hipDeviceAttributeMultiprocessorCount, dev) != hipSuccess) { grid = -1; return; }
        if (hipFuncSetAttribute((const void*)mk_fwd, hipFuncAttributeMaxDynamicSharedMemorySize, LDS_BYTES) != hipSuccess) { fprintf(stderr, "kernel_launch: hipFuncSetAttribute failed\n"); grid = -1; return; }
        if (hipOccupancyMaxActiveBlocksPerMultiprocessor(&per_cu, (const void*)mk_fwd, NWAVES * 64, LDS_BYTES) != hipSuccess || per_cu < 1) fprintf(stderr, "kernel_launch: occupancy query reports %d\n", per_cu);
        (void)hipGetLastError();
        grid = cus;
    }
    if (grid < 0) return;
    if (hipMemsetAsync((char*)d_ws + WS_CTL, 0, CTL_ZERO_BYTES, stream) != hipSuccess) return;
    Args a{};
    for (int i = 0; i < 25; ++i) a.in[i] = (const float*)d_in[i];
    a.out = (float*)d_out; a.ws = (unsigned char*)d_ws;
#if MK_PER_PHASE
    for (int k = 0; k < NPH; ++k) { if (!slot_used(k)) continue; a.ph_lo = k; a.ph_hi = k + 1;
        hipLaunchKernelGGL(mk_fwd, dim3(grid), dim3(NWAVES * 64), LDS_BYTES, stream, a); }
#else
    a.ph_lo = 0; a.ph_hi = NPH;
    hipLaunchKernelGGL(mk_fwd, dim3(grid), dim3(NWAVES * 64), LDS_BYTES, stream, a);
#endif
    const hipError_t le = hipPeekAtLastError();
    if (le != hipSuccess) fprintf(stderr, "kernel_launch: launch failed: %s\n", hipGetErrorName(le));
}
```

Baseline: 7.109 ms.

## Fuse RMSNorm into residual GEMM epilogue and apply row scale in next GEMM

Removes the standalone rmsnorm phase before each in-projection. The residual-add epilogue now writes a gain-scaled bf16 copy of H and per-tile partial sums of squares. The next GEMM builds a per-row rsqrt table in LDS and applies it in its epilogue. Several mixer epilogues are also rewritten to swap MFMA operand order, giving transposed accumulator layouts with vectorized loads and stores. This saves one full read/write pass over H per sub-step and one grid barrier, at the cost of extra epilogue work and a PS buffer.

```diff
diff --git a/kernel.hip b/kernel.hip
--- a/kernel.hip
+++ b/kernel.hip
@@ -27,7 +27,7 @@
 struct StaticOrder {
     int nM, nN, nwg, G, c;
     __host__ __device__ void init(int M, int N, int G_, int c_) { nM = M / BM; nN = N / BM; nwg = nM * nN; G = G_; c = c_; }
-    __host__ __device__ bool next(int i, Unit& u) const {
+    __host__ __device__ __forceinline__ bool next(int i, Unit& u) const {
         const long L = (long)i * G + c; if (L >= nwg) return false;
         int wgid = (int)L; { const int q = nwg / NXCD, r = nwg % NXCD, xcd = wgid % NXCD, off = wgid / NXCD; wgid = (xcd < r ? xcd * (q + 1) : r * (q + 1) + (xcd - r) * q) + off; }
         const int nig = WGM * nN, gid = wgid / nig, fm = gid * WGM, gsz = (nM - fm) < WGM ? (nM - fm) : WGM;
@@ -50,41 +50,71 @@
 __device__ __forceinline__ float silu_f(float x) { return x / (1.0f + __expf(-x)); }
 __device__ __forceinline__ u32x4 pack8(const f32x4 v0, const f32x4 v1) { u32x4 w; w.x = cvt_pk_bf16(v0[0], v0[1]); w.y = cvt_pk_bf16(v0[2], v0[3]); w.z = cvt_pk_bf16(v1[0], v1[1]); w.w = cvt_pk_bf16(v1[2], v1[3]); return w; }
 
+struct RowScale {
+    const PG8_LAS float* RSL;
+    __device__ __forceinline__ void get(float (&rs)[2][4], const Unit& u, int wr, int fr, int fq) const {
+        const PG8_LAS float* t = RSL + (u.pm >> 3) * 256 + wr * 64 + fr;
+#pragma unroll
+        for (int ai = 0; ai < 2; ++ai)
+#pragma unroll
+            for (int m = 0; m < 4; ++m) rs[ai][m] = t[ai * HALF + m * 16];
+    }
+};
+__device__ __forceinline__ void row_scale_table(PG8_LAS float* RSL, const float* PS, int r0) {
+    int tid_ = threadIdx.x; asm volatile("" : "+v"(tid_));
+#pragma unroll
+    for (int k = 0; k < 2; ++k) { const int idx = tid_ + 512 * k, gid = idx >> 8;
+        const f32x4* p = (const f32x4*)(PS + (size_t)((8 * gid + r0) * BM + (idx & 255)) * 32); float s = 0.f;
+#pragma unroll
+        for (int j = 0; j < 8; ++j) { const f32x4 v = p[j]; s += (v[0] + v[1]) + (v[2] + v[3]); }
+        RSL[idx] = rsqrtf(s * (1.0f / 2048.0f) + 1e-6f); }
+    __syncthreads();
+}
 struct EpiSwiGLU {
     static constexpr bool PERM = true, AFTER_DRAIN = false;
-    bf16_t* O; int ldc;
+    bf16_t* O; int ldc; RowScale R;
     __device__ __forceinline__ void operator()(const f32x4 (&acc)[2][2][4][2], const Unit& u, int wr, int wc, int fr, int fq) const {
         const int row0 = u.pm * BM + wr * 64 + fr, col0 = u.pn * HALF + wc * 32 + 8 * fq;
+        float rs[2][4]; R.get(rs, u, wr, fr, fq);
 #pragma unroll
         for (int ai = 0; ai < 2; ++ai)
 #pragma unroll
-            for (int m = 0; m < 4; ++m) { bf16_t* rowp = O + (size_t)(row0 + ai * HALF + m * 16) * ldc + col0;
+            for (int m = 0; m < 4; ++m) { bf16_t* rowp = O + (size_t)(row0 + ai * HALF + m * 16) * ldc + col0; const float s = rs[ai][m];
                 f32x4 o0, o1;
 #pragma unroll
-                for (int i = 0; i < 4; ++i) { o0[i] = silu_f(acc[ai][0][m][0][i]) * acc[ai][1][m][0][i]; o1[i] = silu_f(acc[ai][0][m][1][i]) * acc[ai][1][m][1][i]; }
+                for (int i = 0; i < 4; ++i) { o0[i] = silu_f(acc[ai][0][m][0][i] * s) * (acc[ai][1][m][0][i] * s); o1[i] = silu_f(acc[ai][0][m][1][i] * s) * (acc[ai][1][m][1][i] * s); }
                 *(u32x4*)rowp = pack8(o0, o1); }
     }
 };
 struct EpiResid {
-    static constexpr bool PERM = false, AFTER_DRAIN = false;
-    float* H; int ldc; float scale;
+    static constexpr bool PERM = true, AFTER_DRAIN = false;
+    float* H; int ldc; float scale; const float* gain; bf16_t* HB; float* PS;
     __device__ __forceinline__ void operator()(const f32x4 (&acc)[2][2][4][2], const Unit& u, int wr, int wc, int fr, int fq) const {
-        const int row0 = u.pm * BM + wr * 64 + fr, col0 = u.pn * BM + wc * 32 + 4 * fq;
+        const int row0 = u.pm * BM + wr * 64 + fr, col0 = u.pn * BM + wc * 32 + 8 * fq;
+        f32x4 gv[2][2];
+#pragma unroll
+        for (int bj = 0; bj < 2; ++bj)
+#pragma unroll
+            for (int n = 0; n < 2; ++n) gv[bj][n] = *(const f32x4*)(gain + col0 + bj * HALF + 4 * n);
 #pragma unroll
         for (int ai = 0; ai < 2; ++ai)
 #pragma unroll
-            for (int m = 0; m < 4; ++m) { float* rowp = H + (size_t)(row0 + ai * HALF + m * 16) * ldc + col0;
-#pragma unroll
-                for (int bj = 0; bj < 2; ++bj)
-#pragma unroll
-                    for (int n = 0; n < 2; ++n) { f32x4* p = (f32x4*)(rowp + bj * HALF + n * 16); *p = *p + acc[ai][bj][m][n] * scale; } }
+            for (int m = 0; m < 4; ++m) { const int row = row0 + ai * HALF + m * 16; float* rowp = H + (size_t)row * ldc + col0; bf16_t* hbp = HB + (size_t)row * ldc + col0; float ssq = 0.f;
+#pragma unroll
+                for (int bj = 0; bj < 2; ++bj) { f32x4* p = (f32x4*)(rowp + bj * HALF);
+                    const f32x4 h0 = p[0] + acc[ai][bj][m][0] * scale, h1 = p[1] + acc[ai][bj][m][1] * scale; p[0] = h0; p[1] = h1;
+                    ssq += ((h0[0] * h0[0] + h0[1] * h0[1]) + (h0[2] * h0[2] + h0[3] * h0[3])) + ((h1[0] * h1[0] + h1[1] * h1[1]) + (h1[2] * h1[2] + h1[3] * h1[3]));
+                    *(u32x4*)(hbp + bj * HALF) = pack8(h0 * gv[bj][0], h1 * gv[bj][1]); }
+                ssq += __shfl_xor(ssq, 16); ssq += __shfl_xor(ssq, 32);
+                if (fq == 0) PS[(size_t)row * 32 + u.pn * 4 + wc] = ssq; }
     }
 };
 struct EpiBf16X {
     static constexpr bool PERM = true, AFTER_DRAIN = false;
-    bf16_t* O; int ldc; const float* bias; int npn_main; float* X; int nx;
+    bf16_t* O; int ldc; const float* bias; int npn_main; float* X; int nx; RowScale R;
     __device__ __forceinline__ void operator()(const f32x4 (&acc)[2][2][4][2], const Unit& u, int wr, int wc, int fr, int fq) const {
         const int row0 = u.pm * BM + wr * 64 + fr;
+        float rs[2][4]; R.get(rs, u, wr, fr, fq);
         if (u.pn < npn_main) {
             const int col0 = u.pn * BM + wc * 32 + 8 * fq;
             f32x4 bv[2][2];
@@ -97,7 +127,7 @@
 #pragma unroll
                 for (int m = 0; m < 4; ++m) { bf16_t* rowp = O + (size_t)(row0 + ai * HALF + m * 16) * ldc + col0;
 #pragma unroll
-                    for (int bj = 0; bj < 2; ++bj) { f32x4 v0 = acc[ai][bj][m][0] + bv[bj][0], v1 = acc[ai][bj][m][1] + bv[bj][1];
+                    for (int bj = 0; bj < 2; ++bj) { f32x4 v0 = acc[ai][bj][m][0] * rs[ai][m] + bv[bj][0], v1 = acc[ai][bj][m][1] * rs[ai][m] + bv[bj][1];
                         if (bias) { f32x2 a = gelu_pk((f32x2){v0[0], v0[1]}), b = gelu_pk((f32x2){v0[2], v0[3]}), c = gelu_pk((f32x2){v1[0], v1[1]}), d = gelu_pk((f32x2){v1[2], v1[3]});
                             v0 = (f32x4){a.x, a.y, b.x, b.y}; v1 = (f32x4){c.x, c.y, d.x, d.y}; }
                         *(u32x4*)(rowp + bj * HALF) = pack8(v0, v1); } }
@@ -108,7 +138,7 @@
                 for (int ai = 0; ai < 2; ++ai)
 #pragma unroll
                     for (int m = 0; m < 4; ++m) { float* rowp = X + (size_t)(row0 + ai * HALF + m * 16) * nx + c0;
-                        *(f32x4*)rowp = acc[ai][0][m][0]; *(f32x4*)(rowp + 4) = acc[ai][0][m][1]; }
+                        *(f32x4*)rowp = acc[ai][0][m][0] * rs[ai][m]; *(f32x4*)(rowp + 4) = acc[ai][0][m][1] * rs[ai][m]; }
             }
         }
     }
@@ -258,7 +288,8 @@
 constexpr size_t WS_MIX = WS_BIG + (size_t)SEQ * S_ZX * 2;
 constexpr size_t WS_SCR = WS_MIX + (size_t)SEQ * 4096 * 2;
 constexpr size_t WS_SCR_BYTES = 512 * MiB;
-constexpr size_t WS_END = WS_SCR + WS_SCR_BYTES;
+constexpr size_t WS_PS = WS_SCR + WS_SCR_BYTES;
+constexpr size_t WS_END = WS_PS + (size_t)SEQ * 32 * 4;
 static_assert(WS_H % 256 == 0 && WS_W_SSD_IN % 256 == 0 && WS_W_GLA_IN % 256 == 0, "alignment");
 constexpr size_t SC_XC = 0;
 constexpr size_t SC_DTR = SC_XC + (size_t)SEQ * S_CONVD * 2;
@@ -407,6 +438,18 @@
     }
 }
 
+__device__ __forceinline__ void init_rows(const Ctx& c, const float* X, const float* gain, float* H, bf16* HB, float* PS) {
+    for (int m = c.gw; m < SEQ; m += c.NGW) {
+        const f32x4* xr = (const f32x4*)(X + (size_t)m * DM) + c.lane; const f32x4* gr = (const f32x4*)gain + c.lane;
+        float s = 0.f;
+#pragma unroll
+        for (int j = 0; j < 8; ++j) { const f32x4 v = xr[64 * j], g = gr[64 * j]; s += (v.x * v.x + v.y * v.y) + (v.z * v.z + v.w * v.w);
+            *((f32x4*)(H + (size_t)m * DM) + c.lane + 64 * j) = v; const f32x4 o = v * g; v2u w; w.x = pk2(o.x, o.y); w.y = pk2(o.z, o.w); *((v2u*)(HB + (size_t)m * DM) + c.lane + 64 * j) = w; }
+        s = wave_sum(s);
+        if (c.lane < 32) PS[(size_t)m * 32 + c.lane] = (c.lane == 0) ? s : 0.f;
+    }
+}
+
 __device__ __forceinline__ void ssd_conv_dt(const Ctx& c, const bf16* ZX, const float* cw, const float* cb, const float* DTR, const float* dtb, bf16* XC, float* DT) {
     constexpr int NV = S_CONVD / 8, RB = 8;
     for (int it = c.gtid; it < (SEQ / RB) * NV; it += c.NT) {
@@ -593,18 +636,17 @@
             for (int tt = 2 * ks; tt < 8; ++tt) {
                 const bf16x8 a = frag_rm(Wt, WP, 16 * tt, 32 * ks, c.lane);
 #pragma unroll
-                for (int dt = 0; dt < 4; ++dt) acc[tt][dt] = MFMA16(a, bfr[dt], acc[tt][dt]);
+                for (int dt = 0; dt < 4; ++dt) acc[tt][dt] = MFMA16(bfr[dt], a, acc[tt][dt]);
             }
         }
         const int gq = c.lane >> 4, r = c.lane & 15;
 #pragma unroll
-        for (int tt = 0; tt < 8; ++tt)
-#pragma unroll
-            for (int i = 0; i < 4; ++i) { const int tl = 16 * tt + 4 * gq + i; const size_t t = t0 + tl; const float b = BS[g * 128 + tl];
-#pragma unroll
-                for (int dt = 0; dt < 4; ++dt) { const int col = d0 + 16 * dt + r;
-                    const float u = bf2f(ZZ[t * (2 * U_W) + col]);
-                    MIX[t * U_W + col] = (bf16)f2bf(u * (acc[tt][dt][i] * nw[col] + b)); } }
+        for (int tt = 0; tt < 8; ++tt) { const int tl = 16 * tt + r; const size_t t = t0 + tl; const float b = BS[g * 128 + tl];
+#pragma unroll
+            for (int dt = 0; dt < 4; ++dt) { const int col = d0 + 16 * dt + 4 * gq;
+                const v2u u = *(const v2u*)(ZZ + t * (2 * U_W) + col); const f32x4 w4 = *(const f32x4*)(nw + col); const f32x4 a4 = acc[tt][dt];
+                v2u o; o.x = pk2(bf_lo(u.x) * (a4.x * w4.x + b), bf_hi(u.x) * (a4.y * w4.y + b)); o.y = pk2(bf_lo(u.y) * (a4.z * w4.z + b), bf_hi(u.y) * (a4.w * w4.w + b));
+                *(v2u*)(MIX + t * U_W + col) = o; } }
         __syncthreads();
     }
 }
@@ -656,16 +698,14 @@
 #pragma unroll
             for (int nt = 0; nt < 8; ++nt) { const bf16x8 b = frag_tr(Bt, SS_TP, 32 * ks, 16 * nt, c.lane);
 #pragma unroll
-                for (int pt = 0; pt < 4; ++pt) acc[pt][nt] = MFMA16(afr[pt], b, acc[pt][nt]); }
+                for (int pt = 0; pt < 4; ++pt) acc[pt][nt] = MFMA16(b, afr[pt], acc[pt][nt]); }
         }
         float* stb = ST + ((size_t)(cc * 64 + h) * 64) * 128;
         const int gq = c.lane >> 4, r = c.lane & 15;
 #pragma unroll
         for (int pt = 0; pt < 4; ++pt)
 #pragma unroll
-            for (int i = 0; i < 4; ++i)
-#pragma unroll
-                for (int nt = 0; nt < 8; ++nt) { stb[(16 * pt + 4 * gq + i) * 128 + 16 * nt + r] = acc[pt][nt][i]; if (nt == 7) asm volatile("" ::: "memory"); }
+            for (int nt = 0; nt < 8; ++nt) *(f32x4*)(stb + (16 * pt + r) * 128 + 16 * nt + 4 * gq) = acc[pt][nt];
         __syncthreads();
     }
 }
@@ -728,13 +768,11 @@
 #pragma unroll
                 for (int tl = 0; tl < 4; ++tl) { const bf16x8 a = frag_rm(Ct, SS_TP, 64 * hb + 16 * tl, 32 * ks, c.lane);
 #pragma unroll
-                    for (int pt = 0; pt < 4; ++pt) acc[tl][pt] = MFMA16(a, bfr[pt], acc[tl][pt]); } }
-#pragma unroll
-            for (int tl = 0; tl < 4; ++tl)
-#pragma unroll
-                for (int i = 0; i < 4; ++i) { const float e = __expf(AC[64 * hb + 16 * tl + 4 * gq + i]);
-#pragma unroll
-                    for (int pt = 0; pt < 4; ++pt) acc[tl][pt][i] *= e; }
+                    for (int pt = 0; pt < 4; ++pt) acc[tl][pt] = MFMA16(bfr[pt], a, acc[tl][pt]); } }
+#pragma unroll
+            for (int tl = 0; tl < 4; ++tl) { const float e = __expf(AC[64 * hb + 16 * tl + r]);
+#pragma unroll
+                for (int pt = 0; pt < 4; ++pt) acc[tl][pt] *= e; }
         }
 #pragma unroll
         for (int ks = 0; ks < 4; ++ks) if (ks < 2 * hb + 2) {
@@ -756,27 +794,26 @@
                 v4u aw; aw.x = pk2(v[0], v[1]); aw.y = pk2(v[2], v[3]); aw.z = pk2(v[4], v[5]); aw.w = pk2(v[6], v[7]);
                 const bf16x8 a = __builtin_bit_cast(bf16x8, aw);
 #pragma unroll
-                for (int pt = 0; pt < 4; ++pt) acc[tl][pt] = MFMA16(a, bfr[pt], acc[tl][pt]);
+                for (int pt = 0; pt < 4; ++pt) acc[tl][pt] = MFMA16(bfr[pt], a, acc[tl][pt]);
             }
         }
 #pragma unroll
-        for (int tl = 0; tl < 4; ++tl)
-#pragma unroll
-            for (int i = 0; i < 4; ++i) { const int tr = 64 * hb + 16 * tl + 4 * gq + i; float ssq = 0.f;
-#pragma unroll
-                for (int pt = 0; pt < 4; ++pt) { const float z = bf2f(ZX[(size_t)(t0 + tr) * S_ZX + h * 64 + 16 * pt + r]); const float v = acc[tl][pt][i] * silu(z); acc[tl][pt][i] = v; ssq += v * v; }
-                ssq += __shfl_xor(ssq, 1); ssq += __shfl_xor(ssq, 2); ssq += __shfl_xor(ssq, 4); ssq += __shfl_xor(ssq, 8);
-                if (r == 0) RSS[c.wave * 128 + tr] = ssq; }
-        __syncthreads();
-#pragma unroll
-        for (int tl = 0; tl < 4; ++tl)
-#pragma unroll
-            for (int i = 0; i < 4; ++i) { const int tr = 64 * hb + 16 * tl + 4 * gq + i; float tot = 0.f;
-#pragma unroll
-                for (int w = 0; w < 8; ++w) tot += RSS[w * 128 + tr];
-                const float rs = rsqrtf(tot * (1.f / 512.f) + EPS);
-#pragma unroll
-                for (int pt = 0; pt < 4; ++pt) { const int col = h * 64 + 16 * pt + r; MIX[(size_t)(t0 + tr) * S_DI + col] = (bf16)f2bf(acc[tl][pt][i] * rs * nw[col]); } }
+        for (int tl = 0; tl < 4; ++tl) { const int tr = 64 * hb + 16 * tl + r; float ssq = 0.f;
+#pragma unroll
+            for (int pt = 0; pt < 4; ++pt) { const v2u z = *(const v2u*)(ZX + (size_t)(t0 + tr) * S_ZX + h * 64 + 16 * pt + 4 * gq);
+                f32x4 v = acc[tl][pt]; v.x *= silu(bf_lo(z.x)); v.y *= silu(bf_hi(z.x)); v.z *= silu(bf_lo(z.y)); v.w *= silu(bf_hi(z.y)); acc[tl][pt] = v;
+                ssq += (v.x * v.x + v.y * v.y) + (v.z * v.z + v.w * v.w); }
+            ssq += __shfl_xor(ssq, 16); ssq += __shfl_xor(ssq, 32);
+            if (gq == 0) RSS[c.wave * 128 + tr] = ssq; }
+        __syncthreads();
+#pragma unroll
+        for (int tl = 0; tl < 4; ++tl) { const int tr = 64 * hb + 16 * tl + r; float tot = 0.f;
+#pragma unroll
+            for (int w = 0; w < 8; ++w) tot += RSS[w * 128 + tr];
+            const float rs = rsqrtf(tot * (1.f / 512.f) + EPS);
+#pragma unroll
+            for (int pt = 0; pt < 4; ++pt) { const int col = h * 64 + 16 * pt + 4 * gq; const f32x4 w4 = *(const f32x4*)(nw + col); const f32x4 v = acc[tl][pt] * rs;
+                v2u o; o.x = pk2(v.x * w4.x, v.y * w4.y); o.y = pk2(v.z * w4.z, v.w * w4.w); *(v2u*)(MIX + (size_t)(t0 + tr) * S_DI + col) = o; } }
         }
         __syncthreads();
     }
@@ -829,14 +866,12 @@
 #pragma unroll
                 for (int kt = 0; kt < 8; ++kt) { const bf16x8 b = frag_tr(Kt, GK_P, 32 * ks, 128 * kh + 16 * kt, lane);
 #pragma unroll
-                    for (int v4 = 0; v4 < 4; ++v4) acc[v4][kt] = MFMA16(afr[v4], b, acc[v4][kt]); } }
+                    for (int v4 = 0; v4 < 4; ++v4) acc[v4][kt] = MFMA16(b, afr[v4], acc[v4][kt]); } }
             float* kvb = KV + ((size_t)(cc * 4 + h) * G_HV + c.wave * 64) * G_HK + 128 * kh;
 #pragma unroll
             for (int v4 = 0; v4 < 4; ++v4)
 #pragma unroll
-                for (int i = 0; i < 4; ++i)
-#pragma unroll
-                    for (int kt = 0; kt < 8; ++kt) kvb[(size_t)(16 * v4 + 4 * gq + i) * G_HK + 16 * kt + r] = acc[v4][kt][i];
+                for (int kt = 0; kt < 8; ++kt) *(f32x4*)(kvb + (size_t)(16 * v4 + r) * G_HK + 16 * kt + 4 * gq) = acc[v4][kt];
         }
         __syncthreads();
     }
@@ -896,7 +931,7 @@
 #pragma unroll
             for (int tt = 2 * ks; tt < 4; ++tt) { const bf16x8 a = frag_rm(At, GV_P, 16 * tt, 32 * ks, c.lane);
 #pragma unroll
-                for (int v4 = 0; v4 < 4; ++v4) acc[tt][v4] = MFMA16(a, bfr[v4], acc[tt][v4]); } }
+                for (int v4 = 0; v4 < 4; ++v4) acc[tt][v4] = MFMA16(bfr[v4], a, acc[tt][v4]); } }
         { const bf16* spb = SP + ((size_t)(cc * 4 + h) * G_HV + c.wave * 64) * G_HK;
 #pragma unroll
           for (int ks = 0; ks < 8; ++ks) { bf16x8 bfr[4];
@@ -905,27 +940,24 @@
 #pragma unroll
             for (int tt = 0; tt < 4; ++tt) { const bf16x8 a = frag_rm(Qt, GK_P, 16 * tt, 32 * ks, c.lane);
 #pragma unroll
-                for (int v4 = 0; v4 < 4; ++v4) acc[tt][v4] = MFMA16(a, bfr[v4], acc[tt][v4]); } } }
-#pragma unroll
-        for (int tt = 0; tt < 4; ++tt)
-#pragma unroll
-            for (int i = 0; i < 4; ++i) { float ssq = 0.f;
-#pragma unroll
-                for (int v4 = 0; v4 < 4; ++v4) ssq += acc[tt][v4][i] * acc[tt][v4][i];
-                ssq += __shfl_xor(ssq, 1); ssq += __shfl_xor(ssq, 2); ssq += __shfl_xor(ssq, 4); ssq += __shfl_xor(ssq, 8);
-                if (r == 0) RSS[c.wave * 64 + 16 * tt + 4 * gq + i] = ssq; }
-        __syncthreads();
-#pragma unroll
-        for (int tt = 0; tt < 4; ++tt)
-#pragma unroll
-            for (int i = 0; i < 4; ++i) { const int tr = 16 * tt + 4 * gq + i; float tot = 0.f;
-#pragma unroll
-                for (int w = 0; w < 8; ++w) tot += RSS[w * 64 + tr];
-                const float rs = rsqrtf(tot * (1.f / 512.f) + EPS);
-#pragma unroll
-                for (int v4 = 0; v4 < 4; ++v4) { const int vc = c.wave * 64 + 16 * v4 + r;
-                    const float rg = bf2f(QKVR[(size_t)(t0 + tr) * G_QKVR + 2 * G_DK + G_DV + h * G_HV + vc]);
-                    MIX[(size_t)(t0 + tr) * G_DV + h * G_HV + vc] = (bf16)f2bf(acc[tt][v4][i] * rs * nw[vc] * silu(rg)); } }
+                for (int v4 = 0; v4 < 4; ++v4) acc[tt][v4] = MFMA16(bfr[v4], a, acc[tt][v4]); } } }
+#pragma unroll
+        for (int tt = 0; tt < 4; ++tt) { float ssq = 0.f;
+#pragma unroll
+            for (int v4 = 0; v4 < 4; ++v4) { const f32x4 v = acc[tt][v4]; ssq += (v.x * v.x + v.y * v.y) + (v.z * v.z + v.w * v.w); }
+            ssq += __shfl_xor(ssq, 16); ssq += __shfl_xor(ssq, 32);
+            if (gq == 0) RSS[c.wave * 64 + 16 * tt + r] = ssq; }
+        __syncthreads();
+#pragma unroll
+        for (int tt = 0; tt < 4; ++tt) { const int tr = 16 * tt + r; float tot = 0.f;
+#pragma unroll
+            for (int w = 0; w < 8; ++w) tot += RSS[w * 64 + tr];
+            const float rs = rsqrtf(tot * (1.f / 512.f) + EPS);
+#pragma unroll
+            for (int v4 = 0; v4 < 4; ++v4) { const int vc = c.wave * 64 + 16 * v4 + 4 * gq;
+                const v2u rg = *(const v2u*)(QKVR + (size_t)(t0 + tr) * G_QKVR + 2 * G_DK + G_DV + h * G_HV + vc); const f32x4 w4 = *(const f32x4*)(nw + vc); const f32x4 v = acc[tt][v4] * rs;
+                v2u o; o.x = pk2(v.x * w4.x * silu(bf_lo(rg.x)), v.y * w4.y * silu(bf_hi(rg.x))); o.y = pk2(v.z * w4.z * silu(bf_lo(rg.y)), v.w * w4.w * silu(bf_hi(rg.y)));
+                *(v2u*)(MIX + (size_t)(t0 + tr) * G_DV + h * G_HV + vc) = o; } }
         __syncthreads();
     }
 }
@@ -935,7 +967,8 @@
 __host__ __device__ inline bool slot_used(int k) {
     if (k == 0 || k == PH_FINAL) return true;
     const int s = (k - 1) / 7, j = (k - 1) % 7, kind = step_kind(s);
-    if (kind == KIND_FFN) return j <= 1 || j == 6;
+    if (j == 0) return false;
+    if (kind == KIND_FFN) return j == 1 || j == 6;
     if (kind == KIND_SGU) return j <= 3 || j == 6;
     return true;
 }
@@ -964,7 +997,7 @@
 #define REP(bit) for (int rep_ = 0; rep_ < ((PROBE_DUP >> (bit)) & 1) + 1; ++rep_)
 
     float* H = (float*)(ws + WS_H); bf16* HN = (bf16*)(ws + WS_HN); bf16* BIG = (bf16*)(ws + WS_BIG); bf16* MIX = (bf16*)(ws + WS_MIX);
-    unsigned char* scr = ws + WS_SCR;
+    unsigned char* scr = ws + WS_SCR; float* PS = (float*)(ws + WS_PS);
 
     if (IN(0)) REP(0) {
         FRESH();
@@ -980,29 +1013,25 @@
         convert_matrix<0>(c, INP(17), G_DV, DM, DM, (bf16*)(ws + WS_W_GLA_OUT));
         convert_matrix<0>(c, INP(18), DM, 2 * U_W, 2 * U_W, (bf16*)(ws + WS_W_SGU_IN));
         convert_matrix<0>(c, INP(23), U_W, DM, DM, (bf16*)(ws + WS_W_SGU_OUT));
-        { const f32x4* src = (const f32x4*)INP(0); f32x4* dst = (f32x4*)H;
-          for (int i = c.gtid; i < SEQ * DM / 4; i += c.NT) dst[i] = src[i]; }
+        init_rows(c, INP(0), INP(1), H, HN, PS);
         SEAM();
     }
 
     for (int s = 0; s < 3 * DEPTH; ++s) {
         const int base = 1 + 7 * s, layer = s / 3, sub = s % 3, kind = step_kind(s), mj = layer / 3, fi = layer * 2 + (sub >> 1);
-        if (IN(base)) REP(1) {
-            FRESH();
-            const float* gain = (sub == 1) ? INP(4) + (size_t)layer * DM : INP(1) + (size_t)fi * DM;
-            rmsnorm_rows<true>(c, H, gain, HN);
-            SEAM();
-        }
         if (IN(base + 1)) REP(3) {
+            LAS float* RSL = (LAS float*)(lds + RING_BYTES);
             if (kind == KIND_FFN) {
                 pg8::Gemm g{HN, (const bf16*)(ws + WS_W_FFN_IN + fi * SZ_FFN_IN), SEQ, 2 * DFF, DM}; pg8::StaticOrder S; S.init(SEQ, 2 * DFF, c0.G, (int)blockIdx.x);
-                pg8::EpiSwiGLU E{BIG, DFF};
+                { pg8::Unit u0; S.next(0, u0); pg8::row_scale_table(RSL, PS, u0.pm & 7); }
+                pg8::EpiSwiGLU E{BIG, DFF, pg8::RowScale{RSL}};
                 pg8::gemm_phase<pg8::EpiSwiGLU, pg8::StaticOrder, true, true>(lds + RING_OFF, g, S, E);
             } else {
                 const bf16* W = (const bf16*)(ws + (kind == KIND_SSD ? WS_W_SSD_IN + mj * SZ_SSD_IN : kind == KIND_GLA ? WS_W_GLA_IN : WS_W_SGU_IN));
                 const int Np = kind == KIND_SSD ? S_INP : kind == KIND_GLA ? G_INP : 2 * U_W, ldo = kind == KIND_SSD ? S_ZX : kind == KIND_GLA ? G_QKVR : 2 * U_W;
                 pg8::Gemm g{HN, W, SEQ, Np, DM}; pg8::StaticOrder S; S.init(SEQ, Np, c0.G, (int)blockIdx.x);
-                pg8::EpiBf16X E{BIG, ldo, kind == KIND_SGU ? INP(19) : nullptr, ldo / 256, (float*)(scr + (kind == KIND_SSD ? SC_DTR : SC_GL)), kind == KIND_SSD ? 64 : 16};
+                pg8::EpiBf16X E{BIG, ldo, kind == KIND_SGU ? INP(19) : nullptr, ldo / 256, (float*)(scr + (kind == KIND_SSD ? SC_DTR : SC_GL)), kind == KIND_SSD ? 64 : 16, pg8::RowScale{RSL}};
+                { pg8::Unit u0; S.next(0, u0); pg8::row_scale_table(RSL, PS, u0.pm & 7); }
                 pg8::gemm_phase<pg8::EpiBf16X, pg8::StaticOrder, true, true>(lds + RING_OFF, g, S, E);
             }
             SEAM();
@@ -1029,7 +1058,9 @@
             const bf16* W = (const bf16*)(ws + (kind == KIND_FFN ? WS_W_FFN_OUT + fi * SZ_FFN_OUT : kind == KIND_SSD ? WS_W_SSD_OUT + mj * SZ_SSD_OUT : kind == KIND_GLA ? WS_W_GLA_OUT : WS_W_SGU_OUT));
             const int K = kind == KIND_FFN ? DFF : kind == KIND_GLA ? G_DV : 4096;
             pg8::Gemm g{A, W, SEQ, DM, K}; pg8::StaticOrder S; S.init(SEQ, DM, c0.G, (int)blockIdx.x);
-            pg8::EpiResid E{H, DM, rep_ ? 0.f : (kind == KIND_FFN ? 0.5f : 1.0f)};
+            const int s1 = s + 1, layer1 = s1 / 3, sub1 = s1 % 3;
+            const float* gnext = (s1 == 3 * DEPTH) ? INP(24) : (sub1 == 1) ? INP(4) + (size_t)layer1 * DM : INP(1) + (size_t)(layer1 * 2 + (sub1 >> 1)) * DM;
+            pg8::EpiResid E{H, DM, rep_ ? 0.f : (kind == KIND_FFN ? 0.5f : 1.0f), gnext, HN, PS};
             pg8::gemm_phase<pg8::EpiResid, pg8::StaticOrder, true, true>(lds + RING_OFF, g, S, E);
             SEAM();
         }
```

Result: no change. 7.040 ms (-1.0%).
